# Optimization experiments

Hardware: AMD Instinct MI355X
Metric: run time of the kernel (lower is better)

Reference implementation:

```python
"""One inference step (1 layer) of a hybrid decoder: parallel DSA-style sparse attention branch and LFM2-style short gated convolution branch, merged by per-channel sigmoid gates, followed by a squared-ReLU MLP.

The layer is applied to two request groups that share every weight:
  (i)  prompt: x_prompt (BATCH, SEQ, D_MODEL), positions 0..SEQ-1, causal.
  (ii) sample: x_sample (DEC_BATCH, DEC_SEQ, D_MODEL), positions PAST_LEN..PAST_LEN+DEC_SEQ-1,
       reading a paged K/V/indexer-key cache of PAST_LEN past rows plus a conv buffer.

Cache / state inputs:
  cache_k     (DEPTH, N_POOL, PAGE_SIZE, N_HEADS, HEAD_DIM)  paged attention keys
  cache_v     (DEPTH, N_POOL, PAGE_SIZE, N_HEADS, HEAD_DIM)  paged attention values
  cache_kidx  (DEPTH, N_POOL, PAGE_SIZE, IDX_DIM)            paged indexer keys
  state_conv  (DEPTH, DEC_BATCH, CONV_K-1, CONV_WIDTH)      last 2 conv-input rows
  page_table  (DEC_BATCH, N_PAGES) int32, N_PAGES = PAST_LEN // PAGE_SIZE,
              N_POOL = (DEC_BATCH * N_PAGES * 5) // 4.

Returned tuple:
  y_prompt        (BATCH, SEQ, D_MODEL)
  y_sample        (DEC_BATCH, DEC_SEQ, D_MODEL)
  k_prompt        (DEPTH, BATCH, SEQ, N_HEADS, HEAD_DIM)
  v_prompt        (DEPTH, BATCH, SEQ, N_HEADS, HEAD_DIM)
  kidx_prompt     (DEPTH, BATCH, SEQ, IDX_DIM)
  conv_prompt     (DEPTH, BATCH, CONV_K-1, CONV_WIDTH)
  k_sample        (DEPTH, DEC_BATCH, DEC_SEQ, N_HEADS, HEAD_DIM)
  v_sample        (DEPTH, DEC_BATCH, DEC_SEQ, N_HEADS, HEAD_DIM)
  kidx_sample     (DEPTH, DEC_BATCH, DEC_SEQ, IDX_DIM)
  conv_sample     (DEPTH, DEC_BATCH, CONV_K-1, CONV_WIDTH)
"""
import math
import jax, jax.numpy as jnp
from jax import lax

D_MODEL = 2048
BATCH = 4
SEQ = 2048
DEPTH = 1
DEC_BATCH = 8
DEC_SEQ = 4
PAST_LEN = 16384
PAGE_SIZE = 128

N_HEADS = 8
HEAD_DIM = 128
ATTN_WIDTH = N_HEADS * HEAD_DIM
IDX_HEADS = 16
IDX_DIM = 64
TOPK_MAX = 256
CONV_WIDTH = D_MODEL // 2
CONV_K = 3
D_FF = 4 * D_MODEL
N_BUCKETS = 32
MAX_DISTANCE = 128
Q_BLOCK = 64
EPS = 1e-6
SPLITS = (ATTN_WIDTH, ATTN_WIDTH, ATTN_WIDTH,
          IDX_HEADS * IDX_DIM, IDX_DIM, IDX_HEADS,
          CONV_WIDTH, CONV_WIDTH, CONV_WIDTH,
          D_MODEL, D_MODEL)
N_IN = sum(SPLITS)


def rmsnorm(x, g):
    xf = x.astype(jnp.float32)
    y = xf * lax.rsqrt(jnp.mean(xf * xf, axis=-1, keepdims=True) + EPS)
    return (y * g.astype(jnp.float32)).astype(x.dtype)


def rel_bucket(n):
    n = jnp.maximum(n, 0)
    max_exact = N_BUCKETS // 2
    nf = jnp.maximum(n, max_exact).astype(jnp.float32)
    large = max_exact + (jnp.log(nf / max_exact) / math.log(MAX_DISTANCE / max_exact)
                         * (N_BUCKETS - max_exact)).astype(jnp.int32)
    large = jnp.minimum(large, N_BUCKETS - 1)
    return jnp.where(n < max_exact, n, large)


def split_proj(h, w_in):
    B, T = h.shape[:2]
    p = h @ w_in
    pieces, off = [], 0
    for w in SPLITS:
        pieces.append(p[..., off:off + w])
        off += w
    q, k, v, qi, ki, wi, cx, cb, cc, ga, gb = pieces
    q = q.reshape(B, T, N_HEADS, HEAD_DIM)
    k = k.reshape(B, T, N_HEADS, HEAD_DIM)
    v = v.reshape(B, T, N_HEADS, HEAD_DIM)
    qi = qi.reshape(B, T, IDX_HEADS, IDX_DIM)
    return q, k, v, qi, ki, wi, cx, cb, cc, ga, gb


def indexer_topk(qi, wi, ki, q_pos, topk):
    s = jnp.einsum('bthd,bsd->bths', qi.astype(jnp.float32), ki.astype(jnp.float32)) * (IDX_DIM ** -0.5)
    score = jnp.einsum('bths,bth->bts', jax.nn.relu(s), wi.astype(jnp.float32) * (IDX_HEADS ** -0.5))
    key_pos = jnp.arange(ki.shape[1])
    adm = key_pos[None, None, :] <= q_pos[None, :, None]
    score = jnp.where(adm, score, -jnp.inf)
    _, idx = lax.top_k(score, topk)
    valid = idx <= q_pos[None, :, None]
    return idx, valid


def sparse_attend(q, k_sel, v_sel, idx, valid, q_pos, rel_bias):
    logits = jnp.einsum('bthd,btkhd->bthk', q.astype(jnp.float32), k_sel.astype(jnp.float32)) * (HEAD_DIM ** -0.5)
    bias = rel_bias.astype(jnp.float32)[rel_bucket(q_pos[None, :, None] - idx)]
    logits = logits + jnp.moveaxis(bias, -1, 2)
    logits = jnp.where(valid[:, :, None, :], logits, -jnp.inf)
    p = jax.nn.softmax(logits, axis=-1)
    out = jnp.einsum('bthk,btkhd->bthd', p, v_sel.astype(jnp.float32))
    return out.astype(q.dtype)


def prompt_attention(q, k, v, qi, ki, wi, rel_bias):
    B, T = q.shape[:2]
    topk = min(TOPK_MAX, T // 4)
    nb = T // Q_BLOCK
    bidx = jnp.arange(B)[:, None, None]

    def block(args):
        qb, qib, wib, pos = args
        idx, valid = indexer_topk(qib, wib, ki, pos, topk)
        ks = k[bidx, idx]
        vs = v[bidx, idx]
        return sparse_attend(qb, ks, vs, idx, valid, pos, rel_bias)

    def to_blocks(a):
        return jnp.moveaxis(a.reshape((B, nb, Q_BLOCK) + a.shape[2:]), 1, 0)

    pos = jnp.arange(T).reshape(nb, Q_BLOCK)
    out = lax.map(block, (to_blocks(q), to_blocks(qi), to_blocks(wi), pos))
    return jnp.moveaxis(out, 0, 1).reshape(B, T, N_HEADS, HEAD_DIM)


def sample_attention(q, k_new, v_new, qi, ki_new, wi, cache_k, cache_v, cache_kidx, page_table, rel_bias):
    DB, T = q.shape[:2]
    n_pages = page_table.shape[1]
    ps = cache_k.shape[1]
    past = n_pages * ps
    topk = min(TOPK_MAX, (past + T) // 4)
    ki_past = cache_kidx[page_table].reshape(DB, past, IDX_DIM)
    ki_all = jnp.concatenate([ki_past.astype(ki_new.dtype), ki_new], axis=1)
    q_pos = past + jnp.arange(T)
    idx, valid = indexer_topk(qi, wi, ki_all, q_pos, topk)
    bidx = jnp.arange(DB)[:, None, None]
    in_past = (idx < past)[..., None, None]
    pidx = jnp.minimum(idx, past - 1)
    phys = page_table[bidx, pidx // ps]
    off = pidx % ps
    nidx = jnp.clip(idx - past, 0, T - 1)
    ks = jnp.where(in_past, cache_k[phys, off].astype(k_new.dtype), k_new[bidx, nidx])
    vs = jnp.where(in_past, cache_v[phys, off].astype(v_new.dtype), v_new[bidx, nidx])
    return sparse_attend(q, ks, vs, idx, valid, q_pos, rel_bias)


def causal_conv(u, prev, conv_w):
    T = u.shape[1]
    full = jnp.concatenate([prev.astype(u.dtype), u], axis=1)
    y = sum(conv_w[j] * full[:, j:j + T] for j in range(CONV_K))
    return y, full[:, -(CONV_K - 1):]


def mix_out(attn, conv_y, cb, ga, gb, w_pa, w_pb, w_o):
    B, T = attn.shape[:2]
    a = attn.reshape(B, T, ATTN_WIDTH) @ w_pa
    c = (cb * conv_y) @ w_pb
    m = jax.nn.sigmoid(ga) * a + jax.nn.sigmoid(gb) * c
    return m @ w_o


def mlp(h, w1, w2):
    return jnp.square(jax.nn.relu(h @ w1)) @ w2


def setup_inputs(seed: int = 0) -> dict:
    key = jax.random.key(seed)
    ks = jax.random.split(key, 20)
    n_pages = PAST_LEN // PAGE_SIZE
    n_pool = (DEC_BATCH * n_pages * 5) // 4
    nrm = lambda k, shape, scale: jax.random.normal(k, shape, jnp.float32) * scale
    page_table = jax.random.permutation(ks[0], n_pool)[:DEC_BATCH * n_pages].reshape(DEC_BATCH, n_pages).astype(jnp.int32)
    return {
        "x_prompt": nrm(ks[1], (BATCH, SEQ, D_MODEL), 1.0),
        "x_sample": nrm(ks[2], (DEC_BATCH, DEC_SEQ, D_MODEL), 1.0),
        "cache_k": nrm(ks[3], (DEPTH, n_pool, PAGE_SIZE, N_HEADS, HEAD_DIM), 1.0),
        "cache_v": nrm(ks[4], (DEPTH, n_pool, PAGE_SIZE, N_HEADS, HEAD_DIM), 1.0),
        "cache_kidx": nrm(ks[5], (DEPTH, n_pool, PAGE_SIZE, IDX_DIM), 1.0),
        "state_conv": nrm(ks[6], (DEPTH, DEC_BATCH, CONV_K - 1, CONV_WIDTH), 1.0),
        "page_table": page_table,
        "rel_bias": nrm(ks[7], (N_BUCKETS, N_HEADS), 0.1),
        "norm_mix_g": 1.0 + nrm(ks[8], (DEPTH, D_MODEL), 0.01),
        "w_in": nrm(ks[9], (DEPTH, D_MODEL, N_IN), D_MODEL ** -0.5),
        "conv_w": nrm(ks[10], (DEPTH, CONV_K, CONV_WIDTH), CONV_K ** -0.5),
        "w_pa": nrm(ks[11], (DEPTH, ATTN_WIDTH, D_MODEL), ATTN_WIDTH ** -0.5),
        "w_pb": nrm(ks[12], (DEPTH, CONV_WIDTH, D_MODEL), CONV_WIDTH ** -0.5),
        "w_o": nrm(ks[13], (DEPTH, D_MODEL, D_MODEL), D_MODEL ** -0.5),
        "norm_mlp_g": 1.0 + nrm(ks[14], (DEPTH, D_MODEL), 0.01),
        "w_mlp_in": nrm(ks[15], (DEPTH, D_MODEL, D_FF), D_MODEL ** -0.5),
        "w_mlp_out": nrm(ks[16], (DEPTH, D_FF, D_MODEL), D_FF ** -0.5),
        "norm_final_g": 1.0 + nrm(ks[17], (D_MODEL,), 0.01),
    }


def reference(x_prompt, x_sample, cache_k, cache_v, cache_kidx, state_conv, page_table, rel_bias,
              norm_mix_g, w_in, conv_w, w_pa, w_pb, w_o, norm_mlp_g, w_mlp_in, w_mlp_out, norm_final_g):
    xp, xs = x_prompt, x_sample
    kp_l, vp_l, kip_l, sp_l, ks_l, vs_l, kis_l, ss_l = [], [], [], [], [], [], [], []
    for l in range(DEPTH):
        hp = rmsnorm(xp, norm_mix_g[l])
        qp, kp, vp, qip, kip, wip, cxp, cbp, ccp, gap, gbp = split_proj(hp, w_in[l])
        ap = prompt_attention(qp, kp, vp, qip, kip, wip, rel_bias)
        up = ccp * cxp
        zero_prev = jnp.zeros((up.shape[0], CONV_K - 1, CONV_WIDTH), up.dtype)
        yconv_p, sp = causal_conv(up, zero_prev, conv_w[l])
        xp = xp + mix_out(ap, yconv_p, cbp, gap, gbp, w_pa[l], w_pb[l], w_o[l])
        xp = xp + mlp(rmsnorm(xp, norm_mlp_g[l]), w_mlp_in[l], w_mlp_out[l])
        hs = rmsnorm(xs, norm_mix_g[l])
        qs, kn, vn, qis, kin, wis, cxs, cbs, ccs, gas, gbs = split_proj(hs, w_in[l])
        a_s = sample_attention(qs, kn, vn, qis, kin, wis, cache_k[l], cache_v[l], cache_kidx[l], page_table, rel_bias)
        us = ccs * cxs
        yconv_s, ss = causal_conv(us, state_conv[l], conv_w[l])
        xs = xs + mix_out(a_s, yconv_s, cbs, gas, gbs, w_pa[l], w_pb[l], w_o[l])
        xs = xs + mlp(rmsnorm(xs, norm_mlp_g[l]), w_mlp_in[l], w_mlp_out[l])
        kp_l.append(kp); vp_l.append(vp); kip_l.append(kip); sp_l.append(sp)
        ks_l.append(kn); vs_l.append(vn); kis_l.append(kin); ss_l.append(ss)
    y_prompt = rmsnorm(xp, norm_final_g)
    y_sample = rmsnorm(xs, norm_final_g)
    k_prompt = jnp.stack(kp_l)
    v_prompt = jnp.stack(vp_l)
    kidx_prompt = jnp.stack(kip_l)
    conv_prompt = jnp.stack(sp_l)
    k_sample = jnp.stack(ks_l)
    v_sample = jnp.stack(vs_l)
    kidx_sample = jnp.stack(kis_l)
    conv_sample = jnp.stack(ss_l)
    return (y_prompt, y_sample, k_prompt, v_prompt, kidx_prompt, conv_prompt,
            k_sample, v_sample, kidx_sample, conv_sample)
```

## Files before the change

### kernel.hip

```cpp
#include <hip/hip_runtime.h>
#include <cstdio>
#include <cstdint>

#ifndef MK_N_LAUNCHES
#define MK_N_LAUNCHES 10
#endif

constexpr int T = 2048, NB = 4, MPR = NB * T;
constexpr int DB = 8, DT = 4, MS = DB * DT;
constexpr int MTOT = MPR + MS;
constexpr int MPAD = 8448;
constexpr int D = 2048, AW = 1024, CWD = 1024, FF = 8192, NH = 8, HD = 128, IH = 16, IDM = 64;
constexpr int NIN = 11344, NINP = 11520;
constexpr int PAST = 16384, PAGE = 128, NPAGES = 128, TOPK = 256;
constexpr float EPS = 1e-6f;
constexpr int SSTR = 16448;
constexpr int NKS = PAST + DT;
constexpr size_t OUT_Y = 0, OUT_YS = 16777216, OUT_K = 16842752, OUT_V = 25231360, OUT_KI = 33619968, OUT_CONV = 34144256,
                 OUT_KS = 34152448, OUT_VS = 34185216, OUT_KIS = 34217984, OUT_CONVS = 34220032;

#define GAS __attribute__((address_space(1)))
#define LAS __attribute__((address_space(3)))
typedef unsigned short bf16;
typedef unsigned v4u __attribute__((ext_vector_type(4)));
typedef unsigned v2u __attribute__((ext_vector_type(2)));
typedef float f32x4 __attribute__((ext_vector_type(4)));
typedef float f32x2 __attribute__((ext_vector_type(2)));
typedef float f32x16 __attribute__((ext_vector_type(16)));
typedef short bf16x8 __attribute__((ext_vector_type(8)));
typedef short s16x4 __attribute__((ext_vector_type(4)));
typedef GAS unsigned gu32;
typedef GAS unsigned long long gu64;
typedef unsigned long long u64;
#define RLX_AGENT __ATOMIC_RELAXED, __HIP_MEMORY_SCOPE_AGENT
#define LDS_WAIT() asm volatile("s_waitcnt lgkmcnt(0)" ::: "memory")
#define VM_WAIT() asm volatile("s_waitcnt vmcnt(0)" ::: "memory")

typedef __bf16 bf16x2_t __attribute__((ext_vector_type(2)));
__device__ __forceinline__ unsigned cvt_pk_bf16(float lo, float hi) { const f32x2 v = {lo, hi}; const bf16x2_t b = __builtin_convertvector(v, bf16x2_t); return __builtin_bit_cast(unsigned, b); }
__device__ __forceinline__ v4u pack8(f32x4 a, f32x4 b) { v4u w; w.x = cvt_pk_bf16(a[0], a[1]); w.y = cvt_pk_bf16(a[2], a[3]); w.z = cvt_pk_bf16(b[0], b[1]); w.w = cvt_pk_bf16(b[2], b[3]); return w; }
__device__ __forceinline__ float bf_lo(unsigned w) { return __uint_as_float(w << 16); }
__device__ __forceinline__ float bf_hi(unsigned w) { return __uint_as_float(w & 0xffff0000u); }
__device__ __forceinline__ float sigmoidf_(float v) { return __builtin_amdgcn_rcpf(1.0f + __builtin_amdgcn_exp2f(-1.4426950408889634f * v)); }

namespace pg8 {
#define PG8_LAS __attribute__((address_space(3)))
typedef unsigned short bf16_t;
typedef short bf16x8 __attribute__((ext_vector_type(8)));
typedef float f32x4 __attribute__((ext_vector_type(4)));
typedef unsigned u32x4 __attribute__((ext_vector_type(4)));
constexpr int BM = 256, BK = 64, HALF = 128, HTB = HALF * BK * 2  , STAGE_BYTES = 8 * HTB, NXCD = 8, WGM = 8;

__host__ __device__ __forceinline__ int lds_byte(int r, int c) { const int st = (r >> 4) * 2 + (c >> 5), rr = r & 15, cc = c & 31, ob = rr * 64 + cc * 2; return st * 1024 + (ob ^ (((ob >> 9) & 1) << 5)); }
__host__ __device__ __forceinline__ void stage_rc(int b, int& R, int& C) { const int st = b / 1024, sb = b % 1024, swz = sb ^ (((sb >> 9) & 1) << 5); R = (st >> 1) * 16 + swz / 64; C = (st & 1) * 32 + (swz % 64) / 2; }
__host__ __device__ __forceinline__ int perm32(int rho) { const int n = rho >> 4, i = rho & 15; return 8 * (i >> 2) + 4 * n + (i & 3); }

struct Unit { int pm, pn, seg; };
struct Gemm { const bf16_t* A0; const bf16_t* B0; const bf16_t* A1; const bf16_t* B1; int K; };

struct StaticOrder {
    int nM, nN, nwg, G, c, nseg;
    __host__ __device__ void init(int M, int N, int G_, int c_, int nseg_ = 1) { nM = M / BM; nN = N / BM; nwg = nM * nN; G = G_; c = c_; nseg = nseg_; }
    __host__ __device__ bool next(int i, Unit& u) const {
        const int ii = i / nseg; u.seg = i - ii * nseg;
        const long L = (long)ii * G + c; if (L >= nwg) return false;
        int wgid = (int)L; { const int q = nwg / NXCD, r = nwg % NXCD, xcd = wgid % NXCD, off = wgid / NXCD; wgid = (xcd < r ? xcd * (q + 1) : r * (q + 1) + (xcd - r) * q) + off; }
        const int nig = WGM * nN, gid = wgid / nig, fm = gid * WGM, gsz = (nM - fm) < WGM ? (nM - fm) : WGM;
        u.pm = fm + ((wgid % nig) % gsz); u.pn = (wgid % nig) / gsz; return true;
    }
    __device__ __forceinline__ void a_ready(const Unit&) const {}
    __device__ __forceinline__ void done(const Unit&) const {}
};
template <class Epi, class Sched, bool ALIGN_EPI = false, bool SP2 = false>
__device__ __forceinline__ void gemm_phase(PG8_LAS unsigned char* lds, const Gemm g, const Sched& S, const Epi& E) {
    const int tid = threadIdx.x, wid = __builtin_amdgcn_readfirstlane(tid >> 6), lane = tid & 63, wr = wid >> 2, wc = wid & 3, fr = lane & 15, fq = lane >> 4;
    const int K = g.K, nt = K / BK;
    unsigned voffA[2], voffB[2];
#pragma unroll
    for (int i = 0; i < 2; ++i) { int R, C; stage_rc(tid * 16 + i * 8192, R, C); const int Rb = Epi::PERM ? ((R & ~31) + perm32(R & 31)) : R;
        voffA[i] = (unsigned)(R * K + C) * 2u; voffB[i] = (unsigned)(Rb * K + C) * 2u; }
    const size_t kstep = (size_t)(BK * 2);
    const size_t hstep = (size_t)HALF * K * 2;
    const size_t tstep = 2 * hstep;
    const unsigned ldsw = (unsigned)wid * 1024u;
    const int aoff = lds_byte(wr * 64 + fr, fq * 8), boff = lds_byte(wc * 32 + fr, fq * 8);
#define PG8_SA(b, h) (((b) * 2 + (h)) * HTB)
#define PG8_SB(b, h) ((4 + (b) * 2 + (h)) * HTB)
#define PG8_STAGE(bufoff, gbase, voff) do { _Pragma("unroll") for (int _i = 0; _i < 2; ++_i) \
        __builtin_amdgcn_global_load_lds((const unsigned*)((const char*)(gbase) + (voff)[_i]), (PG8_LAS unsigned*)(lds + (bufoff) + ldsw + _i * 8192), 16, 0, 0); } while (0)
#define PG8_LDA(dst, b, h) do { _Pragma("unroll") for (int m = 0; m < 4; ++m) _Pragma("unroll") for (int k = 0; k < 2; ++k) dst[m][k] = *(const PG8_LAS bf16x8*)(lds + PG8_SA(b, h) + aoff + m * 2048 + k * 1024); } while (0)
#define PG8_LDB(dst, b, h) do { _Pragma("unroll") for (int n = 0; n < 2; ++n) _Pragma("unroll") for (int k = 0; k < 2; ++k) dst[n][k] = *(const PG8_LAS bf16x8*)(lds + PG8_SB(b, h) + boff + n * 2048 + k * 1024); } while (0)
#define PG8_MMA(ai, bj, At, Bt) do { __builtin_amdgcn_s_setprio(1); _Pragma("unroll") for (int m = 0; m < 4; ++m) _Pragma("unroll") for (int n = 0; n < 2; ++n) _Pragma("unroll") for (int k = 0; k < 2; ++k) \
        acc[ai][bj][m][n] = __builtin_amdgcn_mfma_f32_16x16x32_bf16(Bt[n][k], At[m][k], acc[ai][bj][m][n], 0, 0, 0); __builtin_amdgcn_s_setprio(0); } while (0)
#define PG8_WAIT_V(n) asm volatile("s_waitcnt vmcnt(" #n ")" ::: "memory")
#define PG8_WAIT_L(n) asm volatile("s_waitcnt lgkmcnt(" #n ")" ::: "memory")
#define PG8_BAR __builtin_amdgcn_s_barrier()
#define PG8_SCHED __builtin_amdgcn_sched_barrier(0)
    Unit cur, nxt; int ui = 0;
    if (!S.next(0, cur)) return;
    f32x4 acc[2][2][4][2];
#pragma unroll
    for (int a = 0; a < 2; ++a)
#pragma unroll
        for (int b = 0; b < 2; ++b)
#pragma unroll
            for (int m = 0; m < 4; ++m)
#pragma unroll
                for (int n = 0; n < 2; ++n) acc[a][b][m][n] = (f32x4){0.f, 0.f, 0.f, 0.f};
    bf16x8 At[4][2], B0[2][2], B1[2][2];
    const char* cA = (const char*)(cur.seg ? g.A1 : g.A0) + (size_t)cur.pm * tstep; const char* cB = (const char*)(cur.seg ? g.B1 : g.B0) + (size_t)cur.pn * tstep;
    S.a_ready(cur);
    if constexpr (SP2) {
        PG8_STAGE(PG8_SB(0, 0), cB, voffB); PG8_STAGE(PG8_SB(0, 1), cB + hstep, voffB); PG8_STAGE(PG8_SA(0, 0), cA, voffA); PG8_STAGE(PG8_SA(0, 1), cA + hstep, voffA);
        if (wr == 1) PG8_BAR;
        PG8_WAIT_V(2); PG8_BAR;
        PG8_STAGE(PG8_SB(1, 0), cB + kstep, voffB); PG8_STAGE(PG8_SA(1, 0), cA + kstep, voffA); PG8_STAGE(PG8_SB(1, 1), cB + hstep + kstep, voffB);
        PG8_WAIT_V(6); PG8_BAR;
    } else {
        PG8_STAGE(PG8_SB(0, 0), cB, voffB); PG8_STAGE(PG8_SA(0, 0), cA, voffA); PG8_STAGE(PG8_SB(0, 1), cB + hstep, voffB); PG8_STAGE(PG8_SA(0, 1), cA + hstep, voffA);
        if (wr == 1) PG8_BAR;
        PG8_WAIT_V(4); PG8_BAR;
        PG8_STAGE(PG8_SB(1, 0), cB + kstep, voffB); PG8_STAGE(PG8_SA(1, 0), cA + kstep, voffA); PG8_STAGE(PG8_SB(1, 1), cB + hstep + kstep, voffB);
        PG8_WAIT_V(6); PG8_BAR;
    }
    for (;;) {
        const bool has_next = S.next(ui + 1, nxt);
        const char* nA = has_next ? (const char*)(nxt.seg ? g.A1 : g.A0) + (size_t)nxt.pm * tstep : cA; const char* nB = has_next ? (const char*)(nxt.seg ? g.B1 : g.B0) + (size_t)nxt.pn * tstep : cB;
        for (int t = 0; t < nt; t += 2) {
            const bool last = (t == nt - 2);
            const char* a1 = cA + (size_t)(t + 1) * kstep;
            const char* a2 = last ? nA : cA + (size_t)(t + 2) * kstep; const char* b2 = last ? nB : cB + (size_t)(t + 2) * kstep;
            const char* a3 = a2 + kstep; const char* b3 = b2 + kstep;
            if (last && has_next) S.a_ready(nxt);
            if constexpr (SP2) {
            PG8_LDB(B0, 0, 0); PG8_LDB(B1, 0, 1); PG8_SCHED; PG8_LDA(At, 0, 0); PG8_STAGE(PG8_SA(1, 1), a1 + hstep, voffA);
            PG8_WAIT_V(8); PG8_WAIT_L(0); PG8_BAR; PG8_MMA(0, 0, At, B0); PG8_MMA(0, 1, At, B1); PG8_BAR; PG8_SCHED;
            PG8_LDA(At, 0, 1); PG8_STAGE(PG8_SB(0, 0), b2, voffB); PG8_STAGE(PG8_SB(0, 1), b2 + hstep, voffB); PG8_STAGE(PG8_SA(0, 0), a2, voffA);
            PG8_WAIT_V(8); PG8_WAIT_L(0); PG8_BAR; PG8_MMA(1, 0, At, B0); PG8_MMA(1, 1, At, B1); PG8_BAR; PG8_SCHED;
            PG8_LDB(B0, 1, 0); PG8_LDB(B1, 1, 1); PG8_SCHED; PG8_LDA(At, 1, 0); PG8_STAGE(PG8_SA(0, 1), a2 + hstep, voffA);
            PG8_WAIT_V(8); PG8_WAIT_L(0); PG8_BAR; PG8_MMA(0, 0, At, B0); PG8_MMA(0, 1, At, B1); PG8_BAR; PG8_SCHED;
            PG8_LDA(At, 1, 1); PG8_STAGE(PG8_SB(1, 0), b3, voffB); PG8_STAGE(PG8_SB(1, 1), b3 + hstep, voffB); PG8_STAGE(PG8_SA(1, 0), a3, voffA);
            PG8_WAIT_V(8); PG8_WAIT_L(0); PG8_BAR; PG8_MMA(1, 0, At, B0); PG8_MMA(1, 1, At, B1); PG8_BAR; PG8_SCHED;
            } else {
            PG8_LDB(B0, 0, 0); PG8_SCHED; PG8_LDA(At, 0, 0); PG8_STAGE(PG8_SA(1, 1), a1 + hstep, voffA);
            PG8_WAIT_L(8); PG8_BAR; PG8_WAIT_L(0); PG8_MMA(0, 0, At, B0); PG8_BAR; PG8_SCHED;
            PG8_LDB(B1, 0, 1); PG8_STAGE(PG8_SB(0, 0), b2, voffB);
            PG8_BAR; PG8_WAIT_L(0); PG8_MMA(0, 1, At, B1); PG8_BAR;
            PG8_LDA(At, 0, 1); PG8_STAGE(PG8_SA(0, 0), a2, voffA);
            PG8_BAR; PG8_WAIT_L(0); PG8_MMA(1, 0, At, B0); PG8_BAR; PG8_SCHED;
            PG8_STAGE(PG8_SB(0, 1), b2 + hstep, voffB);
            PG8_WAIT_V(6); PG8_BAR; PG8_MMA(1, 1, At, B1); PG8_BAR;
            PG8_LDB(B0, 1, 0); PG8_SCHED; PG8_LDA(At, 1, 0); PG8_STAGE(PG8_SA(0, 1), a2 + hstep, voffA);
            PG8_WAIT_L(8); PG8_BAR; PG8_WAIT_L(0); PG8_MMA(0, 0, At, B0); PG8_BAR; PG8_SCHED;
            PG8_LDB(B1, 1, 1); PG8_STAGE(PG8_SB(1, 0), b3, voffB);
            PG8_BAR; PG8_WAIT_L(0); PG8_MMA(0, 1, At, B1); PG8_BAR;
            PG8_LDA(At, 1, 1); PG8_STAGE(PG8_SA(1, 0), a3, voffA);
            PG8_BAR; PG8_WAIT_L(0); PG8_MMA(1, 0, At, B0); PG8_BAR; PG8_SCHED;
            PG8_STAGE(PG8_SB(1, 1), b3 + hstep, voffB);
            PG8_WAIT_V(6); PG8_BAR; PG8_MMA(1, 1, At, B1); PG8_BAR;
            }
        }
        if constexpr (ALIGN_EPI) { if (wr == 0) PG8_BAR; }
        if constexpr (!Epi::AFTER_DRAIN) { E(acc, cur, wr, wc, fr, fq); S.done(cur); }
        if (!has_next) break;
        if (Epi::NSEG == 1 || cur.seg == Epi::NSEG - 1) {
#pragma unroll
        for (int a = 0; a < 2; ++a)
#pragma unroll
            for (int b = 0; b < 2; ++b)
#pragma unroll
                for (int m = 0; m < 4; ++m)
#pragma unroll
                    for (int n = 0; n < 2; ++n) acc[a][b][m][n] = (f32x4){0.f, 0.f, 0.f, 0.f};
        }
        cur = nxt; cA = nA; cB = nB; ++ui;
        if constexpr (ALIGN_EPI) { if (wr == 1) PG8_BAR; }
    }
    PG8_WAIT_V(0);
    if constexpr (!ALIGN_EPI) { if (wr == 0) PG8_BAR; }
    PG8_BAR;
    if constexpr (Epi::AFTER_DRAIN) { E.fused(acc, cur, wr, wc, fr, fq, lds, wid, lane); S.done(cur); }
#undef PG8_SA
#undef PG8_SB
#undef PG8_STAGE
#undef PG8_LDA
#undef PG8_LDB
#undef PG8_MMA
#undef PG8_WAIT_V
#undef PG8_WAIT_L
#undef PG8_BAR
#undef PG8_SCHED
}
}
#define PG8_SP2 true
#define PG8_ALIGN true

using pg8::Unit;
#define EPI_ROWS(...) _Pragma("unroll") for (int ai = 0; ai < 2; ++ai) _Pragma("unroll") for (int m = 0; m < 4; ++m) { const int rl = 128 * ai + 64 * wr + 16 * m + fr; const int row = u.pm * 256 + rl; (void)row; \
    _Pragma("unroll") for (int bj = 0; bj < 2; ++bj) { const int c8 = 128 * bj + 32 * wc + 8 * fq; f32x4 v0 = acc[ai][bj][m][0], v1 = acc[ai][bj][m][1]; (void)c8; __VA_ARGS__ } }

struct EpiInProj {
    static constexpr bool PERM = true, AFTER_DRAIN = false; static constexpr int NSEG = 1;
    float* out; bf16 *QH, *KH, *VH, *QI, *KIB, *CXB, *SGA, *SGB; float *WI, *QS;
    __device__ __forceinline__ void operator()(f32x4 (&acc)[2][2][4][2], const Unit& u, int wr, int wc, int fr, int fq) const {
        const int pn = u.pn; const bool samp = (u.pm == 32);
        if (pn < 12) {
            const int which = pn >> 2, cb0 = (pn & 3) * 256;
            bf16* HB = QH + (size_t)which * ((size_t)MPR * AW);
            float* op = out + (which == 1 ? OUT_K : OUT_V); float* qs_or_out = out + (which == 1 ? OUT_KS : OUT_VS); if (which == 0) qs_or_out = QS;
            EPI_ROWS({
                const int col = cb0 + c8;
                if (!samp) {
                    const int b = row >> 11, t = row & 2047, h = col >> 7, d = col & 127;
                    *(v4u*)(HB + ((size_t)((b * NH + h) * T + t)) * HD + d) = pack8(v0, v1);
                    if (which) { float* o = op + (size_t)row * AW + col; *(f32x4*)o = v0; *(f32x4*)(o + 4) = v1; }
                } else if (rl < MS) {
                    float* o = qs_or_out + (size_t)rl * AW + col; *(f32x4*)o = v0; *(f32x4*)(o + 4) = v1;
                }
            })
        } else if (pn < 16) {
            const int cb0 = (pn - 12) * 256;
            EPI_ROWS({ if (!samp || rl < MS) *(v4u*)(QI + (size_t)row * 1024 + cb0 + c8) = pack8(v0, v1); })
        } else if (pn == 16) {
            EPI_ROWS({
                if (bj == 0 && (!samp || rl < MS)) {
                    if (wc < 2) { float* o = samp ? out + OUT_KIS + (size_t)rl * IDM + c8 : out + OUT_KI + (size_t)row * IDM + c8; *(f32x4*)o = v0; *(f32x4*)(o + 4) = v1;
                                  *(v4u*)(KIB + (size_t)row * IDM + c8) = pack8(v0, v1); }
                    else if (wc == 2 && fq < 2) { float* o = WI + (size_t)row * IH + 8 * fq; *(f32x4*)o = v0 * 0.03125f; *(f32x4*)(o + 4) = v1 * 0.03125f; }
                }
            })
        } else if (pn < 29) {
            const int sg = (pn - 17) >> 2, cb0 = ((pn - 17) & 3) * 256;
            bf16* P = CXB + (size_t)sg * MPAD * CWD;
            EPI_ROWS({ if (!samp || rl < MS) *(v4u*)(P + (size_t)row * CWD + cb0 + c8) = pack8(v0, v1); })
        } else {
            const bool isb = pn >= 37; const int cb0 = (pn - (isb ? 37 : 29)) * 256; bf16* P = isb ? SGB : SGA;
            EPI_ROWS({ if (!samp || rl < MS) {
                const f32x4 s0 = {sigmoidf_(v0[0]), sigmoidf_(v0[1]), sigmoidf_(v0[2]), sigmoidf_(v0[3])}, s1 = {sigmoidf_(v1[0]), sigmoidf_(v1[1]), sigmoidf_(v1[2]), sigmoidf_(v1[3])};
                *(v4u*)(P + (size_t)row * D + cb0 + c8) = pack8(s0, s1); } })
        }
    }
};

struct EpiMix {
    static constexpr bool PERM = true, AFTER_DRAIN = false; static constexpr int NSEG = 2;
    const bf16 *SGA, *SGB; bf16* MX;
    __device__ __forceinline__ void operator()(f32x4 (&acc)[2][2][4][2], const Unit& u, int wr, int wc, int fr, int fq) const {
        const int cb0 = u.pn * 256;
        if (u.seg == 0) {
            EPI_ROWS({
                const v4u a = *(const v4u*)(SGA + (size_t)row * D + cb0 + c8), b = *(const v4u*)(SGB + (size_t)row * D + cb0 + c8);
                f32x4 r0, r1;
                r0[0] = bf_lo(a.x) * __builtin_amdgcn_rcpf(bf_lo(b.x)); r0[1] = bf_hi(a.x) * __builtin_amdgcn_rcpf(bf_hi(b.x)); r0[2] = bf_lo(a.y) * __builtin_amdgcn_rcpf(bf_lo(b.y)); r0[3] = bf_hi(a.y) * __builtin_amdgcn_rcpf(bf_hi(b.y));
                r1[0] = bf_lo(a.z) * __builtin_amdgcn_rcpf(bf_lo(b.z)); r1[1] = bf_hi(a.z) * __builtin_amdgcn_rcpf(bf_hi(b.z)); r1[2] = bf_lo(a.w) * __builtin_amdgcn_rcpf(bf_lo(b.w)); r1[3] = bf_hi(a.w) * __builtin_amdgcn_rcpf(bf_hi(b.w));
                acc[ai][bj][m][0] = v0 * r0; acc[ai][bj][m][1] = v1 * r1;
            })
        } else {
            EPI_ROWS({
                const v4u b = *(const v4u*)(SGB + (size_t)row * D + cb0 + c8);
                const f32x4 g0 = {bf_lo(b.x), bf_hi(b.x), bf_lo(b.y), bf_hi(b.y)}, g1 = {bf_lo(b.z), bf_hi(b.z), bf_lo(b.w), bf_hi(b.w)};
                *(v4u*)(MX + (size_t)row * D + cb0 + c8) = pack8(v0 * g0, v1 * g1);
            })
        }
    }
};

__device__ __forceinline__ void ssq_add(float* ssq, int row, float s, int fq) {
    s += __shfl_xor(s, 16); s += __shfl_xor(s, 32);
    if (fq == 0) atomicAdd(ssq + row, s);
}

struct EpiWo {
    static constexpr bool PERM = true, AFTER_DRAIN = false; static constexpr int NSEG = 1;
    const float *xp, *xs; float* X2; bf16* XB; float* SSQ;
    __device__ __forceinline__ void operator()(f32x4 (&acc)[2][2][4][2], const Unit& u, int wr, int wc, int fr, int fq) const {
        const int cb0 = u.pn * 256; const bool samp = (u.pm == 32);
#pragma unroll
        for (int ai = 0; ai < 2; ++ai)
#pragma unroll
            for (int m = 0; m < 4; ++m) { const int rl = 128 * ai + 64 * wr + 16 * m + fr; const int row = u.pm * 256 + rl; float s = 0.f;
                const bool valid = !samp || rl < MS; const float* xr = samp ? xs + (size_t)(rl & (MS - 1)) * D : xp + (size_t)row * D;
#pragma unroll
                for (int bj = 0; bj < 2; ++bj) { const int c = cb0 + 128 * bj + 32 * wc + 8 * fq;
                    f32x4 a0 = *(const f32x4*)(xr + c), a1 = *(const f32x4*)(xr + c + 4);
                    if (!valid) { a0 = (f32x4){0.f, 0.f, 0.f, 0.f}; a1 = a0; }
                    const f32x4 v0 = acc[ai][bj][m][0] + a0, v1 = acc[ai][bj][m][1] + a1;
                    *(f32x4*)(X2 + (size_t)row * D + c) = v0; *(f32x4*)(X2 + (size_t)row * D + c + 4) = v1;
                    *(v4u*)(XB + (size_t)row * D + c) = pack8(v0, v1);
                    s += (v0[0] * v0[0] + v0[1] * v0[1]) + (v0[2] * v0[2] + v0[3] * v0[3]) + (v1[0] * v1[0] + v1[1] * v1[1]) + (v1[2] * v1[2] + v1[3] * v1[3]); }
                ssq_add(SSQ, row, s, fq); }
    }
};

struct EpiUp {
    static constexpr bool PERM = true, AFTER_DRAIN = false; static constexpr int NSEG = 1;
    const float* SSQ; bf16* HID;
    __device__ __forceinline__ void operator()(f32x4 (&acc)[2][2][4][2], const Unit& u, int wr, int wc, int fr, int fq) const {
        const int cb0 = u.pn * 256;
#pragma unroll
        for (int ai = 0; ai < 2; ++ai)
#pragma unroll
            for (int m = 0; m < 4; ++m) { const int rl = 128 * ai + 64 * wr + 16 * m + fr; const int row = u.pm * 256 + rl;
                const float rs = __builtin_amdgcn_rsqf(__hip_atomic_load(SSQ + row, RLX_AGENT) * (1.0f / D) + EPS);
#pragma unroll
                for (int bj = 0; bj < 2; ++bj) { const int c = cb0 + 128 * bj + 32 * wc + 8 * fq;
                    f32x4 v0 = acc[ai][bj][m][0] * rs, v1 = acc[ai][bj][m][1] * rs;
#pragma unroll
                    for (int j = 0; j < 4; ++j) { const float a = fmaxf(v0[j], 0.f), b = fmaxf(v1[j], 0.f); v0[j] = a * a; v1[j] = b * b; }
                    *(v4u*)(HID + (size_t)row * FF + c) = pack8(v0, v1); } }
    }
};

struct EpiDown {
    static constexpr bool PERM = true, AFTER_DRAIN = false; static constexpr int NSEG = 1;
    const float* X2; float* out; float* SSQ;
    __device__ __forceinline__ void operator()(f32x4 (&acc)[2][2][4][2], const Unit& u, int wr, int wc, int fr, int fq) const {
        const int cb0 = u.pn * 256; const bool samp = (u.pm == 32);
#pragma unroll
        for (int ai = 0; ai < 2; ++ai)
#pragma unroll
            for (int m = 0; m < 4; ++m) { const int rl = 128 * ai + 64 * wr + 16 * m + fr; const int row = u.pm * 256 + rl; float s = 0.f;
                const bool valid = !samp || rl < MS; float* orow = samp ? out + OUT_YS + (size_t)(rl & (MS - 1)) * D : out + OUT_Y + (size_t)row * D;
#pragma unroll
                for (int bj = 0; bj < 2; ++bj) { const int c = cb0 + 128 * bj + 32 * wc + 8 * fq;
                    const f32x4 v0 = acc[ai][bj][m][0] + *(const f32x4*)(X2 + (size_t)row * D + c), v1 = acc[ai][bj][m][1] + *(const f32x4*)(X2 + (size_t)row * D + c + 4);
                    if (valid) { *(f32x4*)(orow + c) = v0; *(f32x4*)(orow + c + 4) = v1; }
                    s += (v0[0] * v0[0] + v0[1] * v0[1]) + (v0[2] * v0[2] + v0[3] * v0[3]) + (v1[0] * v1[0] + v1[1] * v1[1]) + (v1[2] * v1[2] + v1[3] * v1[3]); }
                ssq_add(SSQ, row, s, fq); }
    }
};
#define XB_TMO      128
#define XB_XCNT(j)  (256  + 64 * (j))
#define XB_XSUB(j)  (1280 + 64 * (j))
#define XB_XGEN(j)  (2304 + 64 * (j))
#define XB_TOP      3328
#define XB_TOPGEN   3392
#define XCD_BAR_WORDS 3456
#define XB_SPIN_CAP (1u << 18)

__device__ __forceinline__ unsigned xb_ld(unsigned* p)              { return __hip_atomic_load(p, __ATOMIC_RELAXED, __HIP_MEMORY_SCOPE_AGENT); }
__device__ __forceinline__ unsigned xb_add(unsigned* p, unsigned v) { return __hip_atomic_fetch_add(p, v, __ATOMIC_RELAXED, __HIP_MEMORY_SCOPE_AGENT); }
__device__ __forceinline__ unsigned xb_xcc_id() { return (unsigned)__builtin_amdgcn_s_getreg((3 << 11) | 20) & 0xFu; }
#define XB_SPIN(cond, bar) do { unsigned _sp = 0; while (cond) { __builtin_amdgcn_s_sleep(1); \
    if ((++_sp & 255u) == 0u) { if (xb_ld(&(bar)[XB_TMO])) break; if (_sp > XB_SPIN_CAP) { atomicAdd(&(bar)[XB_TMO], 1u); break; } } } } while (0)

struct XcdBarrier {
    unsigned* bar; unsigned x;
    volatile LAS unsigned* st;
};

__device__ __forceinline__ XcdBarrier xcd_barrier_post(unsigned* bar, volatile LAS unsigned* st) {
    XcdBarrier b; b.bar = bar; b.x = xb_xcc_id(); b.st = st;
    if (threadIdx.x == 0) (void)xb_add(&bar[XB_XCNT(b.x)], 1u);
    return b;
}
__device__ __forceinline__ void xcd_barrier_complete(unsigned* bar, unsigned x, unsigned& nloc, unsigned& nx) {
    const unsigned G = gridDim.x * gridDim.y * gridDim.z;
    unsigned sum, cnt, mine, sp = 0u;
    for (;;) {
        sum = 0u; cnt = 0u; mine = 0u;
#pragma unroll
        for (unsigned j = 0; j < 16; ++j) { const unsigned c = xb_ld(&bar[XB_XCNT(j)]); sum += c; cnt += (c > 0u) ? 1u : 0u; mine = (j == x) ? c : mine; }
        if (sum == G) break;
        __builtin_amdgcn_s_sleep(1);
        if ((++sp & 255u) == 0u) { if (xb_ld(&bar[XB_TMO])) break; if (sp > XB_SPIN_CAP) { atomicAdd(&bar[XB_TMO], 1u); break; } }
    }
    nloc = mine > 0u ? mine : 1u; nx = cnt > 0u ? cnt : 1u;
}

__device__ __forceinline__ void xcd_barrier(const XcdBarrier& b) {
    asm volatile("s_waitcnt vmcnt(0)" ::: "memory");
    __syncthreads();
    if (threadIdx.x == 0) {
        unsigned* bar = b.bar;
        __builtin_amdgcn_s_waitcnt(0);
        unsigned nloc = b.st[0], nx = b.st[1];
        if (nloc == 0u) { xcd_barrier_complete(bar, b.x, nloc, nx); b.st[0] = nloc; b.st[1] = nx; }
        const unsigned old = xb_add(&bar[XB_XSUB(b.x)], 1u);
        const unsigned gen = old / nloc;
        if (old + 1u == (gen + 1u) * nloc) {
            __builtin_amdgcn_fence(__ATOMIC_RELEASE, "agent");
            asm volatile("s_waitcnt vmcnt(0)" ::: "memory");
            const unsigned og = xb_add(&bar[XB_TOP], 1u);
            const unsigned tg = og / nx;
            if (og + 1u == (tg + 1u) * nx) xb_add(&bar[XB_TOPGEN], 1u);
            else XB_SPIN(xb_ld(&bar[XB_TOPGEN]) == tg, bar);
            __builtin_amdgcn_fence(__ATOMIC_ACQUIRE, "agent");
            xb_add(&bar[XB_XGEN(b.x)], 1u);
            asm volatile("s_waitcnt vmcnt(0)" ::: "memory");
        } else {
            XB_SPIN(xb_ld(&bar[XB_XGEN(b.x)]) == gen, bar);
            __builtin_amdgcn_fence(__ATOMIC_ACQUIRE, "agent");
            asm volatile("s_waitcnt vmcnt(0)" ::: "memory");
        }
    }
    __syncthreads();
}
namespace att {
constexpr int D = 128;
constexpr float THR = 8.f;
constexpr bool WSKIP = false;
constexpr int OSTR = 1024;
constexpr int STRIP_OFF = 69632, STRIP_N = 2368;
typedef unsigned short bf16;
constexpr float SCALE = 0.08838834764831845f;
constexpr int NW = 8, QBLK = 32, KVBLK = 64, QB = NW * QBLK;
constexpr int SHM_V = KVBLK * D * 2, SHM_K = KVBLK * D * 2;
constexpr int LDS_BYTES = 2 * SHM_V + 2 * SHM_K + NW * 64 * 4;

typedef short bf16x8 __attribute__((ext_vector_type(8)));
typedef short s16x4 __attribute__((ext_vector_type(4)));
typedef float f32x16 __attribute__((ext_vector_type(16)));
typedef float f32x4 __attribute__((ext_vector_type(4)));
typedef unsigned u32x4 __attribute__((ext_vector_type(4)));
template <class A, class Bt> struct same_t { static constexpr bool v = false; };
template <class A> struct same_t<A, A> { static constexpr bool v = true; };

#define KSWZ(row, colB) ((row) * 256 + ((colB) ^ (((row) & 7) << 4)))
#define SBAR() __builtin_amdgcn_sched_barrier(0)
__device__ __forceinline__ int v_st(int k, int c) { const int kk = (k & ~0xC) | ((k & 4) << 1) | ((k & 8) >> 1); return ((kk >> 3) * 4 + (c >> 5)) * 512 + ((kk & 7) * 32 + (c & 31)) * 2; }
__device__ __forceinline__ int v_rd_base(int lane) { return ((lane & 3) << 3) | (((lane >> 2) & 3) << 6) | (((lane >> 4) & 1) << 5) | (((lane >> 5) & 1) << 8); }
constexpr int v_rd_off(int d0, int ks, int half) { return d0 * 512 + ks * 4096 + half * 2048; }
__device__ __forceinline__ int crow(int r, int hi) { return (r & 3) + 8 * (r >> 2) + 4 * hi; }
__device__ __forceinline__ unsigned cvtpk(float lo, float hi) {
    unsigned r; asm volatile("v_cvt_pk_bf16_f32 %0, %1, %2" : "=v"(r) : "v"(lo), "v"(hi)); return r;
}
__device__ __forceinline__ bf16x8 pack8(f32x4 a, f32x4 b) {
    u32x4 w = {cvtpk(a[0], a[1]), cvtpk(a[2], a[3]), cvtpk(b[0], b[1]), cvtpk(b[2], b[3])};
    return *reinterpret_cast<bf16x8*>(&w);
}
template <class T> __device__ __forceinline__ bf16x8 load8(const T* p) {
    if constexpr (same_t<T, float>::v) { return pack8(*(const f32x4*)p, *(const f32x4*)(p + 4)); }
    else { return *reinterpret_cast<const bf16x8*>(p); }
}
__device__ __forceinline__ void mask_tile(f32x16& p0, f32x16& p1, int dq, unsigned W) {
    const float NEG = -__builtin_inff();
#pragma unroll
    for (int r = 0; r < 16; ++r) {
        const int c = (r & 3) + 8 * (r >> 2);
        if ((unsigned)(dq - c) >= W) p0[r] = NEG;
        if ((unsigned)(dq - c - 32) >= W) p1[r] = NEG;
    }
}
__device__ __forceinline__ void mask_bias_tile(f32x16& p0, f32x16& p1, unsigned long long w, const __attribute__((address_space(3))) float* sp, int hi) {
    const float NEG = -__builtin_inff();
    const unsigned wl = (unsigned)w >> (4 * hi), wh = (unsigned)(w >> 32) >> (4 * hi);
#pragma unroll
    for (int r = 0; r < 16; ++r) { const int c = (r & 3) + 8 * (r >> 2);
        p0[r] = ((wl >> c) & 1u) ? p0[r] + sp[59 - c] : NEG;
        p1[r] = ((wh >> c) & 1u) ? p1[r] + sp[27 - c] : NEG; }
}
__device__ __forceinline__ void partialSM(f32x16& p0, f32x16& p1, float& m_reg, float& mn, float& alpha) {
    float pmax = p0[0]; for (int r = 1; r < 16; ++r) pmax = fmaxf(pmax, p0[r]); for (int r = 0; r < 16; ++r) pmax = fmaxf(pmax, p1[r]);
    { auto rr = __builtin_amdgcn_permlane32_swap(__float_as_uint(pmax), __float_as_uint(pmax), false, false);
      pmax = fmaxf(__uint_as_float(rr[0]), __uint_as_float(rr[1])); }
    constexpr float C2 = 1.4426950408889634f * SCALE;
    if (__builtin_expect(__all((pmax - m_reg) * SCALE <= THR), 1)) { mn = m_reg; alpha = 1.f; }
    else { mn = fmaxf(m_reg, pmax); alpha = __builtin_amdgcn_exp2f((m_reg - mn) * C2); m_reg = mn; }
    const float mnL = -mn * C2;
    for (int r = 0; r < 16; ++r) p0[r] = fmaf(p0[r], C2, mnL); for (int r = 0; r < 16; ++r) p1[r] = fmaf(p1[r], C2, mnL);
    for (int r = 0; r < 16; ++r) p0[r] = __builtin_amdgcn_exp2f(p0[r]);
}
__device__ __forceinline__ void finishSM(f32x16& p0, f32x16& p1, float alpha, float& l_reg, bf16x8& pa0, bf16x8& pa1, bf16x8& pa2, bf16x8& pa3) {
    for (int r = 0; r < 16; ++r) p1[r] = __builtin_amdgcn_exp2f(p1[r]);
    float ps = 0; for (int r = 0; r < 16; ++r) ps += p0[r]; for (int r = 0; r < 16; ++r) ps += p1[r];
    { auto rr = __builtin_amdgcn_permlane32_swap(__float_as_uint(ps), __float_as_uint(ps), false, false);
      ps = __uint_as_float(rr[0]) + __uint_as_float(rr[1]); }
    l_reg = l_reg * alpha + ps;
#define PK4(P, B_, OUT) do { unsigned a0 = cvtpk(P[B_+0], P[B_+1]), a1 = cvtpk(P[B_+2], P[B_+3]);                          \
        unsigned b0 = cvtpk(P[B_+4], P[B_+5]), b1 = cvtpk(P[B_+6], P[B_+7]);                                             \
        auto r0 = __builtin_amdgcn_permlane32_swap(a0, b0, false, false); auto r1 = __builtin_amdgcn_permlane32_swap(a1, b1, false, false); \
        u32x4 w = {r0[0], r1[0], r0[1], r1[1]}; OUT = *reinterpret_cast<bf16x8*>(&w); } while (0)
    PK4(p0, 0, pa0); PK4(p0, 8, pa1); PK4(p1, 0, pa2); PK4(p1, 8, pa3);
#undef PK4
}
template <int KB, bool SK>
__device__ __forceinline__ void qkt(f32x16& p0, f32x16& p1, const char* K_lds, int r32, int hi, const bf16x8* qr, bool act) {
    if (SK && !act) { const float NEG = -__builtin_inff();
#pragma unroll
        for (int r = 0; r < 16; ++r) { p0[r] = NEG; p1[r] = NEG; } return; }
    p0 = f32x16{}; p1 = f32x16{};
    const char* kb[4];
#pragma unroll
    for (int dd = 0; dd < 4; ++dd) kb[dd] = K_lds + KB * SHM_K + KSWZ(r32, (dd * 16 + hi * 8) * 2);
#pragma unroll
    for (int d0 = 0; d0 < 8; ++d0) { const char* a = kb[d0 & 3] + (d0 >> 2) * 128;
        bf16x8 b0 = *reinterpret_cast<const bf16x8*>(a);
        bf16x8 b1 = *reinterpret_cast<const bf16x8*>(a + 32 * 256);
        p0 = __builtin_amdgcn_mfma_f32_32x32x16_bf16(b0, qr[d0], p0, 0, 0, 0);
        p1 = __builtin_amdgcn_mfma_f32_32x32x16_bf16(b1, qr[d0], p1, 0, 0, 0); }
}
template <int VB, bool SK>
__device__ __forceinline__ void pv_tile(f32x16* o, int vb0, bf16x8 pa0, bf16x8 pa1, bf16x8 pa2, bf16x8 pa3, bool act) {
    if (SK && !act) return;
#define TRRD(dst, off) asm volatile("ds_read_b64_tr_b16 %0, %1 offset:%2" : "=&v"(dst) : "v"(vb0), "i"(off) : "memory")
#define PV_D0(d0) do { s16x4 l0, l1, l2, l3, h0, h1, h2, h3; constexpr int b_ = VB * SHM_V + v_rd_off(d0, 0, 0);     \
        TRRD(l0, b_); TRRD(h0, b_ + 2048); TRRD(l1, b_ + 4096); TRRD(h1, b_ + 6144); TRRD(l2, b_ + 8192); TRRD(h2, b_ + 10240); TRRD(l3, b_ + 12288); TRRD(h3, b_ + 14336); \
        asm volatile("s_waitcnt lgkmcnt(0)" ::: "memory"); SBAR();                 \
        o[d0] = __builtin_amdgcn_mfma_f32_32x32x16_bf16(pa0, (bf16x8){l0[0], l0[1], l0[2], l0[3], h0[0], h0[1], h0[2], h0[3]}, o[d0], 0, 0, 0);   \
        o[d0] = __builtin_amdgcn_mfma_f32_32x32x16_bf16(pa1, (bf16x8){l1[0], l1[1], l1[2], l1[3], h1[0], h1[1], h1[2], h1[3]}, o[d0], 0, 0, 0);   \
        o[d0] = __builtin_amdgcn_mfma_f32_32x32x16_bf16(pa2, (bf16x8){l2[0], l2[1], l2[2], l2[3], h2[0], h2[1], h2[2], h2[3]}, o[d0], 0, 0, 0);   \
        o[d0] = __builtin_amdgcn_mfma_f32_32x32x16_bf16(pa3, (bf16x8){l3[0], l3[1], l3[2], l3[3], h3[0], h3[1], h3[2], h3[3]}, o[d0], 0, 0, 0); } while (0)
    PV_D0(0); PV_D0(1); PV_D0(2); PV_D0(3);
#undef PV_D0
#undef TRRD
}

template <class TIn, class TOut> struct BlockRef { const TIn* Q; const TIn* K; const TIn* V; TOut* O; int P0; const unsigned long long* MW; };
template <class TIn> struct Seam {
    bf16x8 qr[8];
    bf16x8 st_v0, st_v1, st_k0, st_k1; f32x4 sf0, sf1, sf2, sf3;
    f32x4 tq[16];
};
__device__ __forceinline__ int swa_jlo(int P0, int W) { const int lowk = P0 - W + 1; return lowk > 0 ? lowk / KVBLK : 0; }
#define ROW(p, k0, rr) ((p) + (size_t)((k0) + (rr)) * D + sc)
#define VMW() asm volatile("s_waitcnt vmcnt(0)" ::: "memory")
#define VMWN(n) asm volatile("s_waitcnt vmcnt(%0)" :: "i"(n) : "memory")
#define SLOAD_H(Kp, Vp, k0) do { S.st_v0 = load8<TIn>(ROW(Vp, k0, sr)); S.st_v1 = load8<TIn>(ROW(Vp, k0, 32 + sr));              \
                         S.st_k0 = load8<TIn>(ROW(Kp, k0, sr)); S.st_k1 = load8<TIn>(ROW(Kp, k0, 32 + sr)); } while (0)
#define SWRITE_HK(bf) do { *(bf16x8*)(K_lds + (bf) * SHM_K + kws) = S.st_k0; *(bf16x8*)(K_lds + (bf) * SHM_K + kws + 32 * 256) = S.st_k1; } while (0)
#define SWRITE_HV(bf) do { *(bf16x8*)(V_lds + (bf) * SHM_V + vst0) = S.st_v0; *(bf16x8*)(V_lds + (bf) * SHM_V + vst1) = S.st_v1; } while (0)
#define SWRITE_H(bf) do { SWRITE_HV(bf); SWRITE_HK(bf); } while (0)
#define SLOAD_F(p, k0) do { S.sf0 = *(const f32x4*)ROW(p, k0, sr); S.sf1 = *(const f32x4*)(ROW(p, k0, sr) + 4);                \
                            S.sf2 = *(const f32x4*)ROW(p, k0, 32 + sr); S.sf3 = *(const f32x4*)(ROW(p, k0, 32 + sr) + 4); } while (0)
#define SWRITE_KF(bf) do { *(bf16x8*)(K_lds + (bf) * SHM_K + kws) = pack8(S.sf0, S.sf1); *(bf16x8*)(K_lds + (bf) * SHM_K + kws + 32 * 256) = pack8(S.sf2, S.sf3); } while (0)
#define SWRITE_VF(bf) do { *(bf16x8*)(V_lds + (bf) * SHM_V + vst0) = pack8(S.sf0, S.sf1); *(bf16x8*)(V_lds + (bf) * SHM_V + vst1) = pack8(S.sf2, S.sf3); } while (0)
template <class TIn, class TOut>
__device__ __forceinline__ void causal_swa_prime(const BlockRef<TIn, TOut>& cur, int W, char* lds, Seam<TIn>& S) {
    constexpr bool F32 = same_t<TIn, float>::v;
    const int tid = threadIdx.x, wid = __builtin_amdgcn_readfirstlane(tid >> 6), lane = tid & 63, r32 = lane & 31, hi = lane >> 5;
    const int sr = tid >> 4, sc = (tid & 15) * 8, kws = KSWZ(sr, sc * 2); char* K_lds = lds + 2 * SHM_V;
    const int kb0 = swa_jlo(cur.P0, W) * KVBLK;
    for (int d0 = 0; d0 < 8; ++d0) S.qr[d0] = load8<TIn>(cur.Q + (size_t)(wid * QBLK + r32) * D + d0 * 16 + hi * 8);
    if constexpr (F32) { SLOAD_F((const float*)cur.K, kb0); VMW(); SWRITE_KF(0); SBAR(); SLOAD_F((const float*)cur.V, kb0); }
    else { SLOAD_H(cur.K, cur.V, kb0); VMW(); SWRITE_HK(0); }
    __syncthreads();
}
template <class TIn, class TOut>
__device__ __forceinline__ void causal_swa_block(const BlockRef<TIn, TOut>& cur, const BlockRef<TIn, TOut>& nxt, int skv, int W, char* lds, __attribute__((address_space(3))) unsigned char* lds_base3, Seam<TIn>& S) {
    constexpr bool F32 = same_t<TIn, float>::v;
    const int tid = threadIdx.x, wid = __builtin_amdgcn_readfirstlane(tid >> 6), lane = tid & 63, r32 = lane & 31, hi = lane >> 5;
    const int j_lo = swa_jlo(cur.P0, W);
    int j_hi = (cur.P0 + QB - 1) / KVBLK + 1; if (j_hi > skv / KVBLK) j_hi = skv / KVBLK;
    const int NT = j_hi - j_lo;
    const int kbn = swa_jlo(nxt.P0, W) * KVBLK;
    const int qlo = cur.P0 + wid * QBLK, qm = qlo + r32 - 4 * hi;
    char* V_lds = lds; char* K_lds = lds + 2 * SHM_V;
    float* ws = (float*)(lds + 2 * SHM_V + 2 * SHM_K) + wid * 64; float* li_l = ws, * al_l = ws + 32;
    float m_reg = -1e30f, l_reg = 0; f32x16 o[4] = {};
    const int sr = tid >> 4, sc = (tid & 15) * 8, vst0 = v_st(sr, sc), vst1 = v_st(32 + sr, sc), kws = KSWZ(sr, sc * 2);
    const int vb0 = (int)(uintptr_t)V_lds + v_rd_base(lane);
    const TIn* Kh = cur.K; const TIn* Vh = cur.V;
#define RESC(a) do { if (__any((a) < 1.f)) { if (hi == 0) al_l[r32] = (a); asm volatile("s_waitcnt lgkmcnt(0)" ::: "memory");              \
                     for (int d_ = 0; d_ < 4; ++d_) for (int r = 0; r < 16; ++r) o[d_][r] *= al_l[crow(r, hi)]; } } while (0)
#define KBASE(t) ((j_lo + (t)) * KVBLK)
#define ACT(t) (KBASE(t) <= qlo + QBLK - 1 && KBASE(t) + KVBLK - 1 >= qlo - W + 1)
#define LDW(t) (cur.MW[(size_t)(wid * QBLK + r32) * 32 + j_lo + (t)])
#define MASKT(P0_, P1_, W_, t) do { const int kb_ = KBASE(t); mask_bias_tile(P0_, P1_, W_, strip + (qm - kb_ - 59 + 256), hi); } while (0)
    constexpr int NQL = F32 ? 16 : 8;
    constexpr bool SK = WSKIP && !F32;
#define SEAM_K0() do { VMWN(NQL); if constexpr (F32) { SWRITE_KF(0); SBAR(); SLOAD_F((const float*)nxt.V, kbn); } else { SWRITE_HK(0); } SBAR(); } while (0)
    f32x16 pA0, pA1, pB0, pB1; float mnA, mnB, alA, alB; bf16x8 pa0, pa1, pa2, pa3;
    const __attribute__((address_space(3))) float* strip = (const __attribute__((address_space(3))) float*)(lds_base3 + STRIP_OFF);
    unsigned long long wA = LDW(0), wB = NT > 1 ? LDW(1) : 0ull;
    if constexpr (F32) { VMW(); SWRITE_VF(0); SBAR(); } else { SWRITE_HV(0); SBAR(); }
    if (NT > 1) { if constexpr (F32) SLOAD_F((const float*)Kh, KBASE(1)); else SLOAD_H(Kh, Vh, KBASE(1)); }
    SBAR(); qkt<0, SK>(pA0, pA1, K_lds, r32, hi, S.qr, ACT(0));
    if constexpr (F32) { if (NT > 1) { VMW(); SWRITE_KF(1); SBAR(); SLOAD_F((const float*)Vh, KBASE(1)); } }
    MASKT(pA0, pA1, wA, 0); partialSM(pA0, pA1, m_reg, mnA, alA);
    if (NT > 1) { VMW(); if constexpr (F32) { SWRITE_VF(1); SBAR(); if (NT > 2) SLOAD_F((const float*)Kh, KBASE(2)); } else SWRITE_H(1); }
    __syncthreads();
#define HALF_STEP(PX0, PX1, mnX, alX, PY0, PY1, alY, WX, WY, t, KB, VB, SB) do {                                                      \
        if ((t) + 1 < NT) WY = LDW((t) + 1);                                                                                  \
        SBAR(); qkt<KB, SK>(PX0, PX1, K_lds, r32, hi, S.qr, ACT(t));                                             \
        finishSM(PY0, PY1, alY, l_reg, pa0, pa1, pa2, pa3); SBAR();                                                           \
        if ((t) + 1 < NT) { if constexpr (F32) { VMW(); SWRITE_KF(SB); SBAR(); SLOAD_F((const float*)Vh, KBASE((t) + 1)); }  \
                            else { SLOAD_H(Kh, Vh, KBASE((t) + 1)); } SBAR(); }                                               \
        pv_tile<VB, SK>(o, vb0, pa0, pa1, pa2, pa3, ACT((t) - 1)); MASKT(PX0, PX1, WX, (t)); partialSM(PX0, PX1, m_reg, mnX, alX);                                        \
        __syncthreads();                                                                                                      \
        if ((t) + 1 < NT) { VMW(); if constexpr (F32) { SWRITE_VF(SB); SBAR(); if ((t) + 2 < NT) SLOAD_F((const float*)Kh, KBASE((t) + 2)); } \
                            else { SWRITE_H(SB); } }                                                                          \
        RESC(alX); __syncthreads(); } while (0)
    for (int t = 1; t + 1 < NT; t += 2) {
        HALF_STEP(pB0, pB1, mnB, alB, pA0, pA1, alA, wB, wA, t, 1, 0, 0);
        HALF_STEP(pA0, pA1, mnA, alA, pB0, pB1, alB, wA, wB, t + 1, 0, 1, 1);
    }
    const bool even = (NT & 1) == 0;
    if (even) { SBAR(); qkt<1, SK>(pB0, pB1, K_lds, r32, hi, S.qr, ACT(NT - 1)); SBAR(); }
#define QROW(e) (nxt.Q + (size_t)(wid * QBLK + r32) * D + ((e) >> 1) * 16 + hi * 8 + ((e) & 1) * 4)
    if constexpr (F32) { SLOAD_F((const float*)nxt.K, kbn); SBAR();
#pragma unroll
        for (int e = 0; e < 8; ++e) S.tq[e] = *(const f32x4*)QROW(e); }
    else { SLOAD_H(nxt.K, nxt.V, kbn); SBAR();
#pragma unroll
        for (int d0 = 0; d0 < 8; ++d0) S.qr[d0] = load8<TIn>(nxt.Q + (size_t)(wid * QBLK + r32) * D + d0 * 16 + hi * 8); }
    SBAR();
    finishSM(pA0, pA1, alA, l_reg, pa0, pa1, pa2, pa3); SBAR();
    if constexpr (F32) {
#pragma unroll
        for (int e = 8; e < 16; ++e) S.tq[e] = *(const f32x4*)QROW(e); SBAR(); }
#undef QROW
    pv_tile<0, SK>(o, vb0, pa0, pa1, pa2, pa3, ACT(even ? NT - 2 : NT - 1));
    if (even) { MASKT(pB0, pB1, wB, NT - 1); partialSM(pB0, pB1, m_reg, mnB, alB); __syncthreads(); RESC(alB);
        finishSM(pB0, pB1, alB, l_reg, pa0, pa1, pa2, pa3); SBAR(); pv_tile<1, SK>(o, vb0, pa0, pa1, pa2, pa3, ACT(NT - 1)); }
    SBAR(); SEAM_K0();
    if (hi == 0) li_l[r32] = l_reg; asm volatile("s_waitcnt lgkmcnt(0)" ::: "memory");
    float rli[16];
#pragma unroll
    for (int r = 0; r < 16; ++r) rli[r] = __builtin_amdgcn_rcpf(li_l[crow(r, hi)]);
    TOut* Ow = cur.O + (size_t)(wid * QBLK) * OSTR;
#pragma unroll
    for (int r = 0; r < 16; ++r) { const int orow = crow(r, hi);
#pragma unroll
        for (int d0 = 0; d0 < 4; ++d0) { const float v = o[d0][r] * rli[r];
            if constexpr (same_t<TOut, float>::v) { Ow[(size_t)orow * OSTR + d0 * 32 + r32] = v; }
            else { const float vn = __shfl_xor(v, 1);
                   if ((r32 & 1) == 0) *(unsigned*)(Ow + (size_t)orow * OSTR + d0 * 32 + r32) = cvtpk(v, vn); } } }
    if constexpr (F32) {
#pragma unroll
        for (int d0 = 0; d0 < 8; ++d0) S.qr[d0] = pack8(S.tq[2 * d0], S.tq[2 * d0 + 1]); }
    __syncthreads();
#undef RESC
#undef KBASE
#undef ACT
#undef MASKT
#undef LDW
#undef SEAM_K0
#undef HALF_STEP
}
#undef ROW
#undef VMW
#undef VMWN
#undef SLOAD_H
#undef SWRITE_HK
#undef SWRITE_HV
#undef SWRITE_H
#undef SLOAD_F
#undef SWRITE_KF
#undef SWRITE_VF

}

constexpr int NWAVES = 8;
constexpr int NPH = 10;
constexpr int N_LAUNCHES = MK_N_LAUNCHES;
static_assert(N_LAUNCHES == 1 || N_LAUNCHES == NPH, "MK_N_LAUNCHES is 1 or 10");
constexpr int RING_OFF = 0, RING_BYTES = 131072;
constexpr int LDSCTL_OFF = RING_BYTES, MISC_OFF = LDSCTL_OFF + 320;
constexpr int LDS_BYTES = 147456;
static_assert(MISC_OFF + 128 <= LDS_BYTES, "LDS map");

constexpr size_t MiB = 1u << 20;
constexpr size_t al1(size_t x) { return (x + MiB - 1) / MiB * MiB; }
constexpr size_t WS_CTL = 0, CTL_ZERO_BYTES = 1 * MiB;
constexpr size_t WS_WINT = 2 * MiB;
constexpr size_t WS_WPAT = WS_WINT + al1((size_t)NINP * D * 2);
constexpr size_t WS_WPBT = WS_WPAT + al1((size_t)D * AW * 2);
constexpr size_t WS_WOT  = WS_WPBT + al1((size_t)D * CWD * 2);
constexpr size_t WS_W1T  = WS_WOT  + al1((size_t)D * D * 2);
constexpr size_t WS_W2T  = WS_W1T  + al1((size_t)FF * D * 2);
constexpr size_t WS_H    = WS_W2T  + al1((size_t)D * FF * 2);
constexpr size_t WS_QH   = WS_H    + al1((size_t)MPAD * D * 2);
constexpr size_t WS_KH   = WS_QH   + al1((size_t)MPR * AW * 2);
constexpr size_t WS_VH   = WS_KH   + al1((size_t)MPR * AW * 2);
constexpr size_t WS_QI   = WS_VH   + al1((size_t)MPR * AW * 2);
static_assert(WS_KH - WS_QH == (size_t)MPR * AW * 2 && WS_VH - WS_KH == (size_t)MPR * AW * 2, "QH | KH | VH contiguous");
constexpr size_t WS_KIB  = WS_QI   + al1((size_t)MPAD * 1024 * 2);
constexpr size_t WS_WI   = WS_KIB  + al1((size_t)MPAD * IDM * 2);
constexpr size_t WS_CXB  = WS_WI   + al1((size_t)MPAD * IH * 4);
constexpr size_t WS_SGA  = WS_CXB  + al1((size_t)3 * MPAD * CWD * 2);
constexpr size_t WS_SGB  = WS_SGA  + al1((size_t)MPAD * D * 2);
constexpr size_t WS_MASK = WS_SGB  + al1((size_t)MPAD * D * 2);
constexpr size_t WS_ATT  = WS_MASK + al1((size_t)MPR * 32 * 8);
constexpr size_t WS_CBY  = WS_ATT  + al1((size_t)MPAD * AW * 2);
constexpr size_t WS_MX   = WS_CBY  + al1((size_t)MPAD * CWD * 2);
constexpr size_t WS_X2   = WS_MX   + al1((size_t)MPAD * D * 2);
constexpr size_t WS_XB   = WS_X2   + al1((size_t)MPAD * D * 4);
constexpr size_t WS_HID  = WS_XB   + al1((size_t)MPAD * D * 2);
constexpr size_t WS_QS   = WS_HID  + al1((size_t)MPAD * FF * 2);
constexpr size_t WS_SSC  = WS_QS   + al1((size_t)MS * AW * 4);
constexpr size_t WS_SEL  = WS_SSC  + al1((size_t)MS * SSTR * 4);
constexpr size_t WS_END  = WS_SEL  + al1((size_t)MS * TOPK * 4);
constexpr int CW_TMO = 0, CW_CODE = 1;
constexpr int CW_BAR = 4096;
constexpr int CW_SSQ1 = 16384, CW_SSQ2 = 32768;
static_assert((CW_SSQ2 + MPAD) * 4 <= (int)CTL_ZERO_BYTES && CW_BAR + 3456 <= CW_SSQ1 && CW_SSQ1 + MPAD <= CW_SSQ2, "CTL map");

struct Frame {
    LAS unsigned char* lds;
    volatile LAS unsigned* MISC;
    gu32* ctl;
    int tid, lane, wave, vcu, G;
};

__device__ __forceinline__ float wave_sum(float v) {
#pragma unroll
    for (int o = 1; o < 64; o <<= 1) v += __shfl_xor(v, o);
    return v;
}

template <int MODE>
__device__ __forceinline__ void p0_transpose_item(const float* W, int K, int Nsrc, int Ndst, bf16* WT, const float* g, LAS float* scr, int item, int lane) {
    const int nblk = Ndst / 32, kb = item / nblk, nb = item % nblk, k0 = 64 * kb, n0 = 32 * nb;
    const int n = n0 + (lane & 31);
    int src = n; if (MODE == 1) src = n < 4176 ? n : (n >= 4352 ? n - 176 : -1);
#pragma unroll 8
    for (int i = 0; i < 32; ++i) { const int kk = 2 * i + (lane >> 5); float v = 0.f; if (src >= 0) v = W[(size_t)(k0 + kk) * Nsrc + src]; if (MODE == 2) v *= g[k0 + kk]; scr[kk * 33 + (lane & 31)] = v; }
    LDS_WAIT(); asm volatile("" ::: "memory");
    const int c = lane & 7;
#pragma unroll
    for (int j = 0; j < 4; ++j) { const int nn = (lane >> 3) + 8 * j; const LAS float* s = scr + (8 * c) * 33 + nn;
        v4u o; o.x = cvt_pk_bf16(s[0 * 33], s[1 * 33]); o.y = cvt_pk_bf16(s[2 * 33], s[3 * 33]); o.z = cvt_pk_bf16(s[4 * 33], s[5 * 33]); o.w = cvt_pk_bf16(s[6 * 33], s[7 * 33]);
        *(GAS v4u*)(WT + (size_t)(n0 + nn) * K + k0 + 8 * c) = o; }
    LDS_WAIT(); asm volatile("" ::: "memory");
}
__device__ __forceinline__ void rms_row_to_bf16(const float* xrow, const float* g, bf16* orow, int lane) {
    const GAS f32x4* xr = (const GAS f32x4*)xrow + lane; const GAS f32x4* gr = (const GAS f32x4*)g + lane;
    f32x4 v[8]; float s = 0.f;
#pragma unroll
    for (int j = 0; j < 8; ++j) { v[j] = xr[64 * j]; s += (v[j].x * v[j].x + v[j].y * v[j].y) + (v[j].z * v[j].z + v[j].w * v[j].w); }
    const float rs = 1.0f / sqrtf(wave_sum(s) * (1.0f / D) + EPS);
    GAS v2u* o8 = (GAS v2u*)orow + lane;
#pragma unroll
    for (int j = 0; j < 8; ++j) { const f32x4 gg = gr[64 * j]; v2u w; w.x = cvt_pk_bf16(v[j].x * rs * gg.x, v[j].y * rs * gg.y); w.y = cvt_pk_bf16(v[j].z * rs * gg.z, v[j].w * rs * gg.w); o8[64 * j] = w; }
}
struct P0Args { const float *xp, *xs, *gmix, *win, *wpa, *wpb, *wo, *gmlp, *w1, *w2; bf16 *WinT, *WpaT, *WpbT, *WoT, *W1T, *W2T, *H; };
__device__ __forceinline__ void p0_prologue(Frame& F, const P0Args& a) {
    LAS float* scr = (LAS float*)(F.lds + RING_OFF + F.wave * 16384);
    const int gw = F.vcu * NWAVES + F.wave, NGW = F.G * NWAVES;
    constexpr int I_IN = (D / 64) * (NINP / 32), I_PA = (AW / 64) * (D / 32), I_PB = (CWD / 64) * (D / 32), I_O = (D / 64) * (D / 32), I_1 = (D / 64) * (FF / 32), I_2 = (FF / 64) * (D / 32);
    constexpr int NITEMS = I_IN + I_PA + I_PB + I_O + I_1 + I_2;
    for (int it = gw; it < NITEMS; it += NGW) {
        int r = it;
        if (r < I_IN) { p0_transpose_item<1>(a.win, D, NIN, NINP, a.WinT, nullptr, scr, r, F.lane); continue; } r -= I_IN;
        if (r < I_PA) { p0_transpose_item<0>(a.wpa, AW, D, D, a.WpaT, nullptr, scr, r, F.lane); continue; } r -= I_PA;
        if (r < I_PB) { p0_transpose_item<0>(a.wpb, CWD, D, D, a.WpbT, nullptr, scr, r, F.lane); continue; } r -= I_PB;
        if (r < I_O)  { p0_transpose_item<0>(a.wo, D, D, D, a.WoT, nullptr, scr, r, F.lane); continue; } r -= I_O;
        if (r < I_1)  { p0_transpose_item<2>(a.w1, D, FF, FF, a.W1T, a.gmlp, scr, r, F.lane); continue; } r -= I_1;
        p0_transpose_item<0>(a.w2, FF, D, D, a.W2T, nullptr, scr, r, F.lane);
    }
    for (int m = gw; m < MPAD; m += NGW) {
        if (m < MPR) rms_row_to_bf16(a.xp + (size_t)m * D, a.gmix, a.H + (size_t)m * D, F.lane);
        else if (m < MTOT) rms_row_to_bf16(a.xs + (size_t)(m - MPR) * D, a.gmix, a.H + (size_t)m * D, F.lane);
        else { GAS v4u* o = (GAS v4u*)(a.H + (size_t)m * D) + F.lane;
#pragma unroll
            for (int j = 0; j < 4; ++j) o[64 * j] = (v4u){0u, 0u, 0u, 0u}; }
    }
}

__device__ __forceinline__ int rel_bucket(int n) {
    if (n < 16) return n < 0 ? 0 : n;
    int l = 16 + (int)(logf((float)n * (1.0f / 16.0f)) / 2.0794415416798357f * 16.0f);
    return l > 31 ? 31 : l;
}

__device__ __forceinline__ unsigned mono_key(float f) { const unsigned u = __float_as_uint(f); return (u & 0x80000000u) ? ~u : (u | 0x80000000u); }
__device__ __forceinline__ void idx_unit(LAS unsigned char* lds, const bf16* QI, const bf16* KIB, const float* WI, u64* MASKW, int b, int blk, int tid, int wid, int lane) {
    const int t0 = blk * 16 + 2 * wid, r = lane & 31, hf = lane >> 5;
    const int tokA = (r >> 2) & 1, headA = (r & 3) + 4 * (r >> 3);
    const bf16* qp = QI + (size_t)(b * T + t0 + tokA) * 1024 + headA * IDM + 8 * hf;
    bf16x8 af[4];
#pragma unroll
    for (int i = 0; i < 4; ++i) af[i] = *(const bf16x8*)(qp + 16 * i);
    const float* wp = WI + (size_t)(b * T + t0 + hf) * IH;
    f32x4 w4[4];
#pragma unroll
    for (int i = 0; i < 4; ++i) w4[i] = *(const f32x4*)(wp + 4 * i);
    const int nkeys = blk * 16 + 16, nch = (nkeys + 255) >> 8;
    const int ntw = ((t0 + 1) >> 5) + 1;
    const int tme = t0 + hf;
    unsigned skey[64];
    const bf16* kbase = KIB + (size_t)b * T * IDM;
    v4u st[4];
#pragma unroll
    for (int i = 0; i < 4; ++i) st[i] = *(const v4u*)(kbase + (size_t)(tid + 512 * i) * 8);
#pragma unroll
    for (int i = 0; i < 4; ++i) { const int p = tid + 512 * i, key = p >> 3, c16 = p & 7; *(LAS v4u*)(lds + key * 128 + ((c16 ^ (key & 7)) << 4)) = st[i]; }
    __syncthreads();
#pragma unroll
    for (int c = 0; c < 8; ++c) {
        if (c < nch) {
            if (c + 1 < nch) {
#pragma unroll
                for (int i = 0; i < 4; ++i) st[i] = *(const v4u*)(kbase + (size_t)(c + 1) * 256 * IDM + (size_t)(tid + 512 * i) * 8);
            }
            const LAS unsigned char* kb = lds + (c & 1) * 32768;
#pragma unroll
            for (int jt = 0; jt < 8; ++jt) { const int j = 8 * c + jt;
                if (j < ntw) {
                    const int kl = 32 * jt + r;
                    bf16x8 bfr[4];
#pragma unroll
                    for (int i = 0; i < 4; ++i) bfr[i] = *(const LAS bf16x8*)(kb + kl * 128 + (((2 * i + hf) ^ (kl & 7)) << 4));
                    f32x16 acc = {};
#pragma unroll
                    for (int i = 0; i < 4; ++i) acc = __builtin_amdgcn_mfma_f32_32x32x16_bf16(af[i], bfr[i], acc, 0, 0, 0);
                    float s0 = 0.f, s1 = 0.f;
#pragma unroll
                    for (int q = 0; q < 4; ++q) { s0 = fmaf(w4[q][0], fmaxf(acc[4 * q + 0], 0.f), s0); s1 = fmaf(w4[q][1], fmaxf(acc[4 * q + 1], 0.f), s1);
                                                  s0 = fmaf(w4[q][2], fmaxf(acc[4 * q + 2], 0.f), s0); s1 = fmaf(w4[q][3], fmaxf(acc[4 * q + 3], 0.f), s1); }
                    const int key = 32 * j + r;
                    skey[j] = key <= tme ? mono_key(s0 + s1) : 0u;
                } else skey[j] = 0u;
            }
            if (c + 1 < nch) {
#pragma unroll
                for (int i = 0; i < 4; ++i) { const int p = tid + 512 * i, key = p >> 3, c16 = p & 7; *(LAS v4u*)(lds + ((c + 1) & 1) * 32768 + key * 128 + ((c16 ^ (key & 7)) << 4)) = st[i]; }
            }
            __syncthreads();
        } else {
#pragma unroll
            for (int jt = 0; jt < 8; ++jt) skey[8 * c + jt] = 0u;
        }
    }
    unsigned prefix = 0u;
    if (t0 + 1 >= TOPK) {
        for (int bit = 31; bit >= 0; --bit) {
            const unsigned cand = prefix | (1u << bit);
            int cA = 0, cB = 0;
#pragma unroll
            for (int j = 0; j < 64; ++j) if (j < ntw) { const u64 mm = __ballot(skey[j] >= cand); cA += __popc((unsigned)mm); cB += __popc((unsigned)(mm >> 32)); }
            const int cnt = hf ? cB : cA;
            if (cnt >= TOPK) prefix = cand;
        }
    }
    const unsigned theta = (tme < TOPK) ? 1u : prefix;
    u64* mwA = MASKW + (size_t)(b * T + t0) * 32; u64* mwB = mwA + 32;
#pragma unroll
    for (int j2 = 0; j2 < 32; ++j2) {
        u64 m0 = 0, m1 = 0;
        if (2 * j2 < ntw) m0 = __ballot(skey[2 * j2] >= theta);
        if (2 * j2 + 1 < ntw) m1 = __ballot(skey[2 * j2 + 1] >= theta);
        const u64 wA = (m0 & 0xffffffffull) | (m1 << 32), wB = (m0 >> 32) | (m1 & 0xffffffff00000000ull);
        if (lane == 0) mwA[j2] = wA;
        if (lane == 32) mwB[j2] = wB;
    }
}

__device__ __forceinline__ void sidx_tile(const bf16x8 (&af)[2][4], const float* kr, bool f32src, const bf16* krb, const f32x4 (&w4)[2][4], float (&sc)[2], int hf) {
    bf16x8 bfr[4];
#pragma unroll
    for (int i = 0; i < 4; ++i) {
        if (f32src) { const f32x4 a = *(const f32x4*)(kr + 16 * i + 8 * hf), c = *(const f32x4*)(kr + 16 * i + 8 * hf + 4); const v4u p = pack8(a, c); bfr[i] = *(const bf16x8*)&p; }
        else bfr[i] = *(const bf16x8*)(krb + 16 * i + 8 * hf);
    }
#pragma unroll
    for (int pr = 0; pr < 2; ++pr) {
        f32x16 acc = {};
#pragma unroll
        for (int i = 0; i < 4; ++i) acc = __builtin_amdgcn_mfma_f32_32x32x16_bf16(af[pr][i], bfr[i], acc, 0, 0, 0);
        float s0 = 0.f, s1 = 0.f;
#pragma unroll
        for (int q = 0; q < 4; ++q) { s0 = fmaf(w4[pr][q][0], fmaxf(acc[4 * q + 0], 0.f), s0); s1 = fmaf(w4[pr][q][1], fmaxf(acc[4 * q + 1], 0.f), s1);
                                      s0 = fmaf(w4[pr][q][2], fmaxf(acc[4 * q + 2], 0.f), s0); s1 = fmaf(w4[pr][q][3], fmaxf(acc[4 * q + 3], 0.f), s1); }
        sc[pr] = s0 + s1;
    }
}
__device__ __forceinline__ void sidx_unit(const bf16* QI, const bf16* KIB, const float* WI, const float* ckidx, const int* ptab, float* SSC, int b, int chunk, int wid, int lane) {
    const int r = lane & 31, hf = lane >> 5;
    const int tokA = (r >> 2) & 1, headA = (r & 3) + 4 * (r >> 3);
    bf16x8 af[2][4]; f32x4 w4[2][4];
#pragma unroll
    for (int pr = 0; pr < 2; ++pr) {
        const bf16* qp = QI + (size_t)(MPR + b * DT + 2 * pr + tokA) * 1024 + headA * IDM + 8 * hf;
        const float* wp = WI + (size_t)(MPR + b * DT + 2 * pr + hf) * IH;
#pragma unroll
        for (int i = 0; i < 4; ++i) { af[pr][i] = *(const bf16x8*)(qp + 16 * i); w4[pr][i] = *(const f32x4*)(wp + 4 * i); }
    }
#pragma unroll
    for (int tl = 0; tl < 2; ++tl) {
        const int s = chunk * 512 + wid * 64 + tl * 32 + r;
        const int phys = ptab[b * NPAGES + (s >> 7)];
        const float* kr = ckidx + ((size_t)phys * PAGE + (s & 127)) * IDM;
        float sc[2];
        sidx_tile(af, kr, true, nullptr, w4, sc, hf);
        SSC[(size_t)(b * DT + hf) * SSTR + s] = sc[0];
        SSC[(size_t)(b * DT + 2 + hf) * SSTR + s] = sc[1];
    }
    if (chunk == 0 && wid == 0) {
        const int n = r < DT ? r : DT - 1;
        float sc[2];
        sidx_tile(af, nullptr, false, KIB + (size_t)(MPR + b * DT + n) * IDM, w4, sc, hf);
        if (r < DT) { SSC[(size_t)(b * DT + hf) * SSTR + PAST + r] = sc[0]; SSC[(size_t)(b * DT + 2 + hf) * SSTR + PAST + r] = sc[1]; }
    }
}

struct ConvArgs { const bf16* CXB; const float* convw; const float* sconv; bf16* CBY; float* out; };
__device__ __forceinline__ void unpack8(const v4u w, float (&f)[8]) { f[0] = bf_lo(w.x); f[1] = bf_hi(w.x); f[2] = bf_lo(w.y); f[3] = bf_hi(w.y); f[4] = bf_lo(w.z); f[5] = bf_hi(w.z); f[6] = bf_lo(w.w); f[7] = bf_hi(w.w); }
__device__ __forceinline__ void conv_items(Frame& F, const ConvArgs& a) {
    const bf16* CX = a.CXB; const bf16* CB = a.CXB + (size_t)MPAD * CWD; const bf16* CC = a.CXB + (size_t)2 * MPAD * CWD;
    const long gt = (long)F.vcu * 512 + F.tid, NGT = (long)F.G * 512;
    for (long it = gt; it < (long)MTOT * 128; it += NGT) {
        const int row = (int)(it >> 7), c0 = (int)(it & 127) * 8;
        float w0[8], w1[8], w2[8];
#pragma unroll
        for (int j = 0; j < 8; ++j) { w0[j] = a.convw[c0 + j]; w1[j] = a.convw[CWD + c0 + j]; w2[j] = a.convw[2 * CWD + c0 + j]; }
        float u[3][8];
        const bool samp = row >= MPR; const int tt = samp ? ((row - MPR) & (DT - 1)) : (row & (T - 1));
#pragma unroll
        for (int k = 0; k < 3; ++k) {
            const int ts = tt - 2 + k;
            if (ts >= 0) { float a8[8], b8[8]; unpack8(*(const v4u*)(CX + (size_t)(row - 2 + k) * CWD + c0), a8); unpack8(*(const v4u*)(CC + (size_t)(row - 2 + k) * CWD + c0), b8);
#pragma unroll
                for (int j = 0; j < 8; ++j) u[k][j] = a8[j] * b8[j]; }
            else if (samp) { const int bb = (row - MPR) >> 2; const float* sp = a.sconv + ((size_t)bb * 2 + (ts + 2)) * CWD + c0;
#pragma unroll
                for (int j = 0; j < 8; ++j) u[k][j] = sp[j]; }
            else {
#pragma unroll
                for (int j = 0; j < 8; ++j) u[k][j] = 0.f; }
        }
        float cb8[8]; unpack8(*(const v4u*)(CB + (size_t)row * CWD + c0), cb8);
        f32x4 y0, y1;
#pragma unroll
        for (int j = 0; j < 4; ++j) { y0[j] = cb8[j] * (w0[j] * u[0][j] + w1[j] * u[1][j] + w2[j] * u[2][j]); y1[j] = cb8[4 + j] * (w0[4 + j] * u[0][4 + j] + w1[4 + j] * u[1][4 + j] + w2[4 + j] * u[2][4 + j]); }
        *(v4u*)(a.CBY + (size_t)row * CWD + c0) = pack8(y0, y1);
        float* so = nullptr;
        if (!samp) { if (tt >= T - 2) so = a.out + OUT_CONV + ((size_t)(row >> 11) * 2 + (tt - (T - 2))) * CWD + c0; }
        else if (tt >= DT - 2) so = a.out + OUT_CONVS + ((size_t)((row - MPR) >> 2) * 2 + (tt - (DT - 2))) * CWD + c0;
        if (so) {
#pragma unroll
            for (int j = 0; j < 8; ++j) so[j] = u[2][j]; }
    }
}

__device__ __forceinline__ void ssel_unit(LAS unsigned char* lds, const float* SSC, int* SEL, int q, int tid, int wid, int lane) {
    LAS int* cw = (LAS int*)lds;
    const int tq = q & (DT - 1);
    unsigned v[33];
#pragma unroll
    for (int i = 0; i < 33; ++i) { const int idx = tid + 512 * i; unsigned k = 0u;
        if (idx < PAST || (idx < NKS && idx - PAST <= tq)) k = mono_key(SSC[(size_t)q * SSTR + idx]);
        v[i] = k; }
    unsigned prefix = 0u;
    for (int bit = 31; bit >= 0; --bit) {
        const unsigned cand = prefix | (1u << bit);
        int c = 0;
#pragma unroll
        for (int i = 0; i < 33; ++i) c += __popcll(__ballot(v[i] >= cand));
        const int par = bit & 1;
        if (lane == 0) cw[par * 8 + wid] = c;
        __syncthreads();
        int tot = 0;
#pragma unroll
        for (int w = 0; w < 8; ++w) tot += cw[par * 8 + w];
        if (tot >= TOPK) prefix = cand;
    }
    const unsigned theta = prefix;
    int mycnt = 0;
#pragma unroll
    for (int i = 0; i < 33; ++i) mycnt += __popcll(__ballot(v[i] >= theta));
    __syncthreads();
    if (lane == 0) cw[64 + wid] = mycnt;
    __syncthreads();
    int base = 0;
#pragma unroll
    for (int w = 0; w < 8; ++w) if (w < wid) base += cw[64 + w];
    const u64 ltmask = (1ull << lane) - 1ull;
#pragma unroll
    for (int i = 0; i < 33; ++i) { const u64 mm = __ballot(v[i] >= theta);
        if (v[i] >= theta) { const int pos = base + __popcll(mm & ltmask); if (pos < TOPK) SEL[q * TOPK + pos] = tid + 512 * i; }
        base += __popcll(mm); }
    __syncthreads();
}

struct SAttArgs { const float *QS, *knew, *vnew, *ck, *cv, *relb; const int *ptab, *SEL; bf16* ATT; };
__device__ __forceinline__ void satt_unit(LAS unsigned char* lds, const SAttArgs& a, int q, int h, int tid, int wid, int lane) {
    LAS float* lg = (LAS float*)lds;
    LAS float* red = lg + 256;
    LAS float* part = lg + 512;
    LAS int* rowoff = (LAS int*)(lg + 1024);
    const int b = q >> 2, tq = q & 3, qpos = PAST + tq;
    if (tid < TOPK) { const int s = a.SEL[q * TOPK + tid]; int ro;
        if (s < PAST) ro = a.ptab[b * NPAGES + (s >> 7)] * PAGE + (s & 127); else ro = -(1 + (s - PAST));
        rowoff[tid] = ro;
        lg[tid] = a.relb[rel_bucket(qpos - s) * NH + h]; }
    __syncthreads();
    const int l16 = lane & 15, kq = lane >> 4;
    const f32x4 q0 = *(const f32x4*)(a.QS + (size_t)q * AW + h * HD + 8 * l16), q1 = *(const f32x4*)(a.QS + (size_t)q * AW + h * HD + 8 * l16 + 4);
#pragma unroll
    for (int i = 0; i < 8; ++i) { const int k = 32 * wid + 4 * i + kq; const int ro = rowoff[k];
        const float* kr = ro >= 0 ? a.ck + ((size_t)ro * NH + h) * HD : a.knew + ((size_t)(b * DT + (-ro - 1))) * AW + h * HD;
        const f32x4 k0 = *(const f32x4*)(kr + 8 * l16), k1 = *(const f32x4*)(kr + 8 * l16 + 4);
        float d = (q0[0] * k0[0] + q0[1] * k0[1]) + (q0[2] * k0[2] + q0[3] * k0[3]) + (q1[0] * k1[0] + q1[1] * k1[1]) + (q1[2] * k1[2] + q1[3] * k1[3]);
        d += __shfl_xor(d, 1); d += __shfl_xor(d, 2); d += __shfl_xor(d, 4); d += __shfl_xor(d, 8);
        if (l16 == 0) lg[k] = lg[k] + d * 0.08838834764831845f; }
    __syncthreads();
    float mx = fmaxf(fmaxf(lg[lane], lg[lane + 64]), fmaxf(lg[lane + 128], lg[lane + 192]));
#pragma unroll
    for (int o = 1; o < 64; o <<= 1) mx = fmaxf(mx, __shfl_xor(mx, o));
    const float e0 = __expf(lg[lane] - mx), e1 = __expf(lg[lane + 64] - mx), e2 = __expf(lg[lane + 128] - mx), e3 = __expf(lg[lane + 192] - mx);
    const float ssum = wave_sum((e0 + e1) + (e2 + e3));
    __syncthreads();
    if (wid == 0) { lg[lane] = e0; lg[lane + 64] = e1; lg[lane + 128] = e2; lg[lane + 192] = e3; }
    __syncthreads();
    const int g = tid >> 7, d = tid & 127; float o = 0.f;
#pragma unroll 8
    for (int k = 64 * g; k < 64 * g + 64; ++k) { const int ro = rowoff[k];
        const float* vr = ro >= 0 ? a.cv + ((size_t)ro * NH + h) * HD : a.vnew + ((size_t)(b * DT + (-ro - 1))) * AW + h * HD;
        o = fmaf(lg[k], vr[d], o); }
    part[g * 128 + d] = o;
    __syncthreads();
    if (tid < 128) { const float r = ((part[tid] + part[128 + tid]) + (part[256 + tid] + part[384 + tid])) / ssum;
        a.ATT[(size_t)(MPR + q) * AW + h * HD + tid] = (bf16)(cvt_pk_bf16(r, 0.f) & 0xffffu); }
    __syncthreads();
    (void)red;
}

__device__ __forceinline__ void final_norm(Frame& F, float* out, const float* SSQ2, const float* gf) {
    const int gw = F.vcu * NWAVES + F.wave, NGW = F.G * NWAVES;
    for (int m = gw; m < MTOT; m += NGW) {
        float* row = m < MPR ? out + OUT_Y + (size_t)m * D : out + OUT_YS + (size_t)(m - MPR) * D;
        const float rs = 1.0f / sqrtf(__hip_atomic_load(SSQ2 + m, RLX_AGENT) * (1.0f / D) + EPS);
        GAS f32x4* xr = (GAS f32x4*)row + F.lane; const GAS f32x4* gr = (const GAS f32x4*)gf + F.lane;
#pragma unroll
        for (int j = 0; j < 8; ++j) { const f32x4 v = xr[64 * j], gg = gr[64 * j]; xr[64 * j] = v * rs * gg; }
    }
}

struct Args { const void* in[18]; float* out; unsigned char* ws; int ph_lo, ph_hi; };

template <int PH_LO, int PH_HI>
__global__ void __launch_bounds__(NWAVES * 64, 2) fwd(Args args) {
    extern __shared__ __attribute__((aligned(16))) unsigned char lds[];
    Frame F;
    F.lds = (LAS unsigned char*)lds;
    F.MISC = (volatile LAS unsigned*)(F.lds + MISC_OFF);
    F.tid = threadIdx.x; F.lane = F.tid & 63; F.wave = __builtin_amdgcn_readfirstlane(F.tid >> 6);
    F.G = gridDim.x; { const int bx = blockIdx.x; F.vcu = (F.G % 8 == 0) ? (bx % 8) * (F.G / 8) + bx / 8 : bx; }
    F.ctl = (gu32*)(args.ws + WS_CTL);
#define x_prompt ((const float*)args.in[0])
#define x_sample ((const float*)args.in[1])
#define cache_k ((const float*)args.in[2])
#define cache_v ((const float*)args.in[3])
#define cache_kidx ((const float*)args.in[4])
#define state_conv ((const float*)args.in[5])
#define page_table ((const int*)args.in[6])
#define rel_bias ((const float*)args.in[7])
#define norm_mix_g ((const float*)args.in[8])
#define w_in ((const float*)args.in[9])
#define conv_w ((const float*)args.in[10])
#define w_pa ((const float*)args.in[11])
#define w_pb ((const float*)args.in[12])
#define w_o ((const float*)args.in[13])
#define norm_mlp_g ((const float*)args.in[14])
#define w_mlp_in ((const float*)args.in[15])
#define w_mlp_out ((const float*)args.in[16])
#define norm_final_g ((const float*)args.in[17])
#define out (args.out)
#define WinT ((bf16*)(args.ws + WS_WINT))
#define WpaT ((bf16*)(args.ws + WS_WPAT))
#define WpbT ((bf16*)(args.ws + WS_WPBT))
#define WoT ((bf16*)(args.ws + WS_WOT))
#define W1T ((bf16*)(args.ws + WS_W1T))
#define W2T ((bf16*)(args.ws + WS_W2T))
#define HBUF ((bf16*)(args.ws + WS_H))
#define QH ((bf16*)(args.ws + WS_QH))
#define KH ((bf16*)(args.ws + WS_KH))
#define VH ((bf16*)(args.ws + WS_VH))
#define QI ((bf16*)(args.ws + WS_QI))
#define KIB ((bf16*)(args.ws + WS_KIB))
#define WI ((float*)(args.ws + WS_WI))
#define CXB ((bf16*)(args.ws + WS_CXB))
#define SGA ((bf16*)(args.ws + WS_SGA))
#define SGB ((bf16*)(args.ws + WS_SGB))
#define MASKW ((u64*)(args.ws + WS_MASK))
#define ATT ((bf16*)(args.ws + WS_ATT))
#define CBY ((bf16*)(args.ws + WS_CBY))
#define MX ((bf16*)(args.ws + WS_MX))
#define X2 ((float*)(args.ws + WS_X2))
#define XB ((bf16*)(args.ws + WS_XB))
#define HID ((bf16*)(args.ws + WS_HID))
#define QS ((float*)(args.ws + WS_QS))
#define SSC ((float*)(args.ws + WS_SSC))
#define SEL ((int*)(args.ws + WS_SEL))
#define SSQ1 ((float*)(args.ws + WS_CTL) + CW_SSQ1)
#define SSQ2 ((float*)(args.ws + WS_CTL) + CW_SSQ2)

    for (int u = F.tid; u < (LDS_BYTES - LDSCTL_OFF) / 4; u += NWAVES * 64) ((LAS unsigned*)(F.lds + LDSCTL_OFF))[u] = 0u;
    __syncthreads();
    XcdBarrier bar; bar.bar = (unsigned*)(F.ctl + CW_BAR); bar.x = 0; bar.st = nullptr;
    if (N_LAUNCHES == 1) bar = xcd_barrier_post((unsigned*)(F.ctl + CW_BAR), F.MISC + 8);
#define GRID_BAR() do { if (N_LAUNCHES == 1) xcd_barrier(bar); } while (0)
    constexpr int lo = PH_LO, hi = PH_HI;
#ifndef PHASE_MASK
#define PHASE_MASK 0x3ff
#endif
#define IN(k) (((PHASE_MASK >> (k)) & 1) && lo <= (k) && (k) < hi)
#define BOTH(k) (IN(k) && IN((k) + 1))

    if (IN(0)) { asm volatile("; PHASE_MARK 0" ::: "memory");
        P0Args a{x_prompt, x_sample, norm_mix_g, w_in, w_pa, w_pb, w_o, norm_mlp_g, w_mlp_in, w_mlp_out, WinT, WpaT, WpbT, WoT, W1T, W2T, HBUF};
        p0_prologue(F, a);
        if (BOTH(0)) GRID_BAR();
    }
    if (IN(1)) { asm volatile("; PHASE_MARK 1" ::: "memory");
        pg8::Gemm g{HBUF, WinT, HBUF, WinT, D}; pg8::StaticOrder S; S.init(MPAD, NINP, F.G, (int)blockIdx.x);
        EpiInProj E{out, QH, KH, VH, QI, KIB, CXB, SGA, SGB, WI, QS};
        pg8::gemm_phase<EpiInProj, pg8::StaticOrder, PG8_ALIGN, PG8_SP2>(F.lds + RING_OFF, g, S, E);
        if (BOTH(1)) GRID_BAR();
    }
    if (IN(2)) { asm volatile("; PHASE_MARK 2" ::: "memory");
        for (int L = F.vcu; L < 256; L += F.G) {
            idx_unit(F.lds, QI, KIB, WI, MASKW, L >> 7, L & 127, F.tid, F.wave, F.lane);
            const int L2 = 511 - L;
            idx_unit(F.lds, QI, KIB, WI, MASKW, L2 >> 7, L2 & 127, F.tid, F.wave, F.lane);
        }
        for (int L = F.vcu; L < 256; L += F.G) sidx_unit(QI, KIB, WI, cache_kidx, page_table, SSC, L >> 5, L & 31, F.wave, F.lane);
        ConvArgs ca{CXB, conv_w, state_conv, CBY, out};
        conv_items(F, ca);
        if (BOTH(2)) GRID_BAR();
    }
    if (IN(3)) { asm volatile("; PHASE_MARK 3" ::: "memory");
        typedef att::BlockRef<bf16, bf16> BR;
        auto mkref = [&](int L) { const int bh = L >> 3, qb = L & 7, b = bh >> 3, h = bh & 7; BR r;
            r.Q = QH + ((size_t)bh * T + (size_t)qb * 256) * HD; r.K = KH + (size_t)bh * T * HD; r.V = VH + (size_t)bh * T * HD;
            r.O = ATT + ((size_t)b * T + (size_t)qb * 256) * AW + h * HD; r.P0 = qb * 256; r.MW = MASKW + ((size_t)b * T + (size_t)qb * 256) * 32; return r; };
        auto mkstrip = [&](int L) { const int h = (L >> 3) & 7; const float c31 = rel_bias[31 * NH + h];
            for (int i = F.tid; i < att::STRIP_N; i += NWAVES * 64) { const int dist = i - 256;
                ((LAS float*)(F.lds + att::STRIP_OFF))[i] = (dist >= 0 && dist < 113) ? (rel_bias[rel_bucket(dist) * NH + h] - c31) * (1.0f / att::SCALE) : 0.f; } };
        if (F.vcu < 256) {
            int L = F.vcu; BR cur = mkref(L);
            att::Seam<bf16> S;
            mkstrip(L);
            att::causal_swa_prime<bf16, bf16>(cur, 1 << 30, (char*)lds, S);
            for (;;) {
                const bool last = L + F.G >= 256;
                const BR nxt = last ? cur : mkref(L + F.G);
                att::causal_swa_block<bf16, bf16>(cur, nxt, T, 1 << 30, (char*)lds, F.lds, S);
                if (last) break;
                cur = nxt; L += F.G;
                mkstrip(L); __syncthreads();
            }
        }
        VM_WAIT(); __syncthreads();
        if (F.G == 256) { if ((F.vcu & 7) == 0) ssel_unit(F.lds, SSC, SEL, F.vcu >> 3, F.tid, F.wave, F.lane); }
        else for (int q = F.vcu; q < MS; q += F.G) ssel_unit(F.lds, SSC, SEL, q, F.tid, F.wave, F.lane);
        if (BOTH(3)) GRID_BAR();
    }
    if (IN(4)) { asm volatile("; PHASE_MARK 4" ::: "memory");
        SAttArgs sa{QS, out + OUT_KS, out + OUT_VS, cache_k, cache_v, rel_bias, page_table, SEL, ATT};
        for (int L = F.vcu; L < MS * NH; L += F.G) satt_unit(F.lds, sa, L >> 3, L & 7, F.tid, F.wave, F.lane);
        if (BOTH(4)) GRID_BAR();
    }
    if (IN(5)) { asm volatile("; PHASE_MARK 5" ::: "memory");
        pg8::Gemm g{ATT, WpaT, CBY, WpbT, AW}; pg8::StaticOrder S; S.init(MPAD, D, F.G, (int)blockIdx.x, 2);
        EpiMix E{SGA, SGB, MX};
        pg8::gemm_phase<EpiMix, pg8::StaticOrder, PG8_ALIGN, PG8_SP2>(F.lds + RING_OFF, g, S, E);
        if (BOTH(5)) GRID_BAR();
    }
    if (IN(6)) { asm volatile("; PHASE_MARK 6" ::: "memory");
        pg8::Gemm g{MX, WoT, MX, WoT, D}; pg8::StaticOrder S; S.init(MPAD, D, F.G, (int)blockIdx.x);
        EpiWo E{x_prompt, x_sample, X2, XB, SSQ1};
        pg8::gemm_phase<EpiWo, pg8::StaticOrder, PG8_ALIGN, PG8_SP2>(F.lds + RING_OFF, g, S, E);
        if (BOTH(6)) GRID_BAR();
    }
    if (IN(7)) { asm volatile("; PHASE_MARK 7" ::: "memory");
        pg8::Gemm g{XB, W1T, XB, W1T, D}; pg8::StaticOrder S; S.init(MPAD, FF, F.G, (int)blockIdx.x);
        EpiUp E{SSQ1, HID};
        pg8::gemm_phase<EpiUp, pg8::StaticOrder, PG8_ALIGN, PG8_SP2>(F.lds + RING_OFF, g, S, E);
        if (BOTH(7)) GRID_BAR();
    }
    if (IN(8)) { asm volatile("; PHASE_MARK 8" ::: "memory");
        pg8::Gemm g{HID, W2T, HID, W2T, FF}; pg8::StaticOrder S; S.init(MPAD, D, F.G, (int)blockIdx.x);
        EpiDown E{X2, out, SSQ2};
        pg8::gemm_phase<EpiDown, pg8::StaticOrder, PG8_ALIGN, PG8_SP2>(F.lds + RING_OFF, g, S, E);
        if (BOTH(8)) GRID_BAR();
    }
    if (IN(9)) asm volatile("; PHASE_MARK 9" ::: "memory");
    if (IN(9)) final_norm(F, out, SSQ2, norm_final_g);
#undef IN
#undef BOTH
#undef GRID_BAR
}
#undef x_prompt
#undef x_sample
#undef cache_k
#undef cache_v
#undef cache_kidx
#undef state_conv
#undef page_table
#undef rel_bias
#undef norm_mix_g
#undef w_in
#undef conv_w
#undef w_pa
#undef w_pb
#undef w_o
#undef norm_mlp_g
#undef w_mlp_in
#undef w_mlp_out
#undef norm_final_g
#undef out
#undef WinT
#undef WpaT
#undef WpbT
#undef WoT
#undef W1T
#undef W2T
#undef HBUF
#undef QH
#undef KH
#undef VH
#undef QI
#undef KIB
#undef WI
#undef CXB
#undef SGA
#undef SGB
#undef MASKW
#undef ATT
#undef CBY
#undef MX
#undef X2
#undef XB
#undef HID
#undef QS
#undef SSC
#undef SEL
#undef SSQ1
#undef SSQ2

template <int PH_LO, int PH_HI> static bool launch_range(int grid, const Args& a, hipStream_t stream) {
    static bool attr = false;
    if (!attr) { if (hipFuncSetAttribute((const void*)fwd<PH_LO, PH_HI>, hipFuncAttributeMaxDynamicSharedMemorySize, LDS_BYTES) != hipSuccess) { fprintf(stderr, "kernel_launch: hipFuncSetAttribute failed\n"); return false; } attr = true; }
    hipLaunchKernelGGL((fwd<PH_LO, PH_HI>), dim3(grid), dim3(NWAVES * 64), LDS_BYTES, stream, a);
    const hipError_t le = hipPeekAtLastError();
    if (le != hipSuccess) { fprintf(stderr, "kernel_launch: launch of phases [%d,%d) failed: %s\n", PH_LO, PH_HI, hipGetErrorName(le)); return false; }
    return true;
}
extern "C" void kernel_launch(void* const* d_in, const int* in_sizes, int n_in, void* d_out, int out_size, void* d_ws, size_t ws_size, hipStream_t stream) {
    static int grid = 0;
    if (grid == 0) {
        if (n_in != 18 || ws_size < WS_END) { fprintf(stderr, "kernel_launch: built for 18 inputs and >= %zu bytes of workspace; got n_in %d, ws %zu; nothing launched\n", (size_t)WS_END, n_in, ws_size); grid = -1; return; }
        int dev = 0, cus = 0;
        if (hipGetDevice(&dev) != hipSuccess || hipDeviceGetAttribute(&cus, hipDeviceAttributeMultiprocessorCount, dev) != hipSuccess) { grid = -1; return; }
        grid = cus;
    }
    if (grid < 0) return;
    (void)in_sizes; (void)out_size;
    if (hipMemsetAsync((char*)d_ws + WS_CTL, 0, CTL_ZERO_BYTES, stream) != hipSuccess) { fprintf(stderr, "kernel_launch: hipMemsetAsync failed\n"); return; }
    Args a{};
    for (int i = 0; i < 18; ++i) a.in[i] = d_in[i];
    a.out = (float*)d_out; a.ws = (unsigned char*)d_ws;
    if constexpr (N_LAUNCHES == 1) { launch_range<0, NPH>(grid, a, stream); }
    else {
        if (!launch_range<0, 1>(grid, a, stream)) return;
        if (!launch_range<1, 2>(grid, a, stream)) return;
        if (!launch_range<2, 3>(grid, a, stream)) return;
        if (!launch_range<3, 4>(grid, a, stream)) return;
        if (!launch_range<4, 5>(grid, a, stream)) return;
        if (!launch_range<5, 6>(grid, a, stream)) return;
        if (!launch_range<6, 7>(grid, a, stream)) return;
        if (!launch_range<7, 8>(grid, a, stream)) return;
        if (!launch_range<8, 9>(grid, a, stream)) return;
        launch_range<9, 10>(grid, a, stream);
    }
}
```

Measured before the change: 1.623 ms.

## Switch to single persistent launch with grid barriers and rework per-phase register handling

Sets the default launch count from ten to one, so all phases run inside one persistent kernel separated by cross-XCD grid barriers instead of separate launches. Thread ids are recomputed per phase from mbcnt, and kernel arguments are read through the kernarg segment pointer, apparently to cut register pressure across the fused kernel. The indexer top-k ballots are grouped to skip empty word groups, and sched barriers are added in the sparse selection. The attention phase no longer pipelines across blocks, which gives up cross-unit prefetch. The single launch depends on every workgroup being co-resident for the spin barriers.

```diff
diff --git a/kernel.hip b/kernel.hip
--- a/kernel.hip
+++ b/kernel.hip
@@ -3,7 +3,7 @@
 #include <cstdint>
 
 #ifndef MK_N_LAUNCHES
-#define MK_N_LAUNCHES 10
+#define MK_N_LAUNCHES 1
 #endif
 
 constexpr int T = 2048, NB = 4, MPR = NB * T;
@@ -72,8 +72,9 @@
     __device__ __forceinline__ void done(const Unit&) const {}
 };
 template <class Epi, class Sched, bool ALIGN_EPI = false, bool SP2 = false>
-__device__ __forceinline__ void gemm_phase(PG8_LAS unsigned char* lds, const Gemm g, const Sched& S, const Epi& E) {
-    const int tid = threadIdx.x, wid = __builtin_amdgcn_readfirstlane(tid >> 6), lane = tid & 63, wr = wid >> 2, wc = wid & 3, fr = lane & 15, fq = lane >> 4;
+__device__ __forceinline__ void gemm_phase(PG8_LAS unsigned char* lds, const Gemm g, const Sched& S, const Epi& E, int tid_in) {
+    int tid_ = tid_in; asm volatile("" : "+v"(tid_));
+    const int tid = tid_, wid = __builtin_amdgcn_readfirstlane(tid >> 6), lane = tid & 63, wr = wid >> 2, wc = wid & 3, fr = lane & 15, fq = lane >> 4;
     const int K = g.K, nt = K / BK;
     unsigned voffA[2], voffB[2];
 #pragma unroll
@@ -347,10 +348,11 @@
 struct XcdBarrier {
     unsigned* bar; unsigned x;
     volatile LAS unsigned* st;
+    int w0;
 };
 
 __device__ __forceinline__ XcdBarrier xcd_barrier_post(unsigned* bar, volatile LAS unsigned* st) {
-    XcdBarrier b; b.bar = bar; b.x = xb_xcc_id(); b.st = st;
+    XcdBarrier b; b.bar = bar; b.x = xb_xcc_id(); b.st = st; b.w0 = __builtin_amdgcn_readfirstlane(threadIdx.x >> 6);
     if (threadIdx.x == 0) (void)xb_add(&bar[XB_XCNT(b.x)], 1u);
     return b;
 }
@@ -371,7 +373,7 @@
 __device__ __forceinline__ void xcd_barrier(const XcdBarrier& b) {
     asm volatile("s_waitcnt vmcnt(0)" ::: "memory");
     __syncthreads();
-    if (threadIdx.x == 0) {
+    if (b.w0 == 0 && __builtin_amdgcn_mbcnt_hi(~0u, __builtin_amdgcn_mbcnt_lo(~0u, 0u)) == 0u) {
         unsigned* bar = b.bar;
         __builtin_amdgcn_s_waitcnt(0);
         unsigned nloc = b.st[0], nx = b.st[1];
@@ -526,9 +528,9 @@
 #define SWRITE_KF(bf) do { *(bf16x8*)(K_lds + (bf) * SHM_K + kws) = pack8(S.sf0, S.sf1); *(bf16x8*)(K_lds + (bf) * SHM_K + kws + 32 * 256) = pack8(S.sf2, S.sf3); } while (0)
 #define SWRITE_VF(bf) do { *(bf16x8*)(V_lds + (bf) * SHM_V + vst0) = pack8(S.sf0, S.sf1); *(bf16x8*)(V_lds + (bf) * SHM_V + vst1) = pack8(S.sf2, S.sf3); } while (0)
 template <class TIn, class TOut>
-__device__ __forceinline__ void causal_swa_prime(const BlockRef<TIn, TOut>& cur, int W, char* lds, Seam<TIn>& S) {
+__device__ __forceinline__ void causal_swa_prime(const BlockRef<TIn, TOut>& cur, int W, char* lds, Seam<TIn>& S, int tid_in) {
     constexpr bool F32 = same_t<TIn, float>::v;
-    const int tid = threadIdx.x, wid = __builtin_amdgcn_readfirstlane(tid >> 6), lane = tid & 63, r32 = lane & 31, hi = lane >> 5;
+    const int tid = tid_in, wid = __builtin_amdgcn_readfirstlane(tid >> 6), lane = tid & 63, r32 = lane & 31, hi = lane >> 5;
     const int sr = tid >> 4, sc = (tid & 15) * 8, kws = KSWZ(sr, sc * 2); char* K_lds = lds + 2 * SHM_V;
     const int kb0 = swa_jlo(cur.P0, W) * KVBLK;
     for (int d0 = 0; d0 < 8; ++d0) S.qr[d0] = load8<TIn>(cur.Q + (size_t)(wid * QBLK + r32) * D + d0 * 16 + hi * 8);
@@ -537,9 +539,9 @@
     __syncthreads();
 }
 template <class TIn, class TOut>
-__device__ __forceinline__ void causal_swa_block(const BlockRef<TIn, TOut>& cur, const BlockRef<TIn, TOut>& nxt, int skv, int W, char* lds, __attribute__((address_space(3))) unsigned char* lds_base3, Seam<TIn>& S) {
+__device__ __forceinline__ void causal_swa_block(const BlockRef<TIn, TOut>& cur, const BlockRef<TIn, TOut>& nxt, int skv, int W, char* lds, __attribute__((address_space(3))) unsigned char* lds_base3, Seam<TIn>& S, int tid_in) {
     constexpr bool F32 = same_t<TIn, float>::v;
-    const int tid = threadIdx.x, wid = __builtin_amdgcn_readfirstlane(tid >> 6), lane = tid & 63, r32 = lane & 31, hi = lane >> 5;
+    const int tid = tid_in, wid = __builtin_amdgcn_readfirstlane(tid >> 6), lane = tid & 63, r32 = lane & 31, hi = lane >> 5;
     const int j_lo = swa_jlo(cur.P0, W);
     int j_hi = (cur.P0 + QB - 1) / KVBLK + 1; if (j_hi > skv / KVBLK) j_hi = skv / KVBLK;
     const int NT = j_hi - j_lo;
@@ -813,13 +815,16 @@
             for (int jt = 0; jt < 8; ++jt) skey[8 * c + jt] = 0u;
         }
     }
+    const int ng = (ntw + 7) >> 3;
     unsigned prefix = 0u;
     if (t0 + 1 >= TOPK) {
         for (int bit = 31; bit >= 0; --bit) {
             const unsigned cand = prefix | (1u << bit);
             int cA = 0, cB = 0;
 #pragma unroll
-            for (int j = 0; j < 64; ++j) if (j < ntw) { const u64 mm = __ballot(skey[j] >= cand); cA += __popc((unsigned)mm); cB += __popc((unsigned)(mm >> 32)); }
+            for (int g = 0; g < 8; ++g) if (g < ng) {
+#pragma unroll
+                for (int jj = 0; jj < 8; ++jj) { const u64 mm = __ballot(skey[8 * g + jj] >= cand); cA += __popc((unsigned)mm); cB += __popc((unsigned)(mm >> 32)); } }
             const int cnt = hf ? cB : cA;
             if (cnt >= TOPK) prefix = cand;
         }
@@ -827,13 +832,18 @@
     const unsigned theta = (tme < TOPK) ? 1u : prefix;
     u64* mwA = MASKW + (size_t)(b * T + t0) * 32; u64* mwB = mwA + 32;
 #pragma unroll
-    for (int j2 = 0; j2 < 32; ++j2) {
-        u64 m0 = 0, m1 = 0;
-        if (2 * j2 < ntw) m0 = __ballot(skey[2 * j2] >= theta);
-        if (2 * j2 + 1 < ntw) m1 = __ballot(skey[2 * j2 + 1] >= theta);
-        const u64 wA = (m0 & 0xffffffffull) | (m1 << 32), wB = (m0 >> 32) | (m1 & 0xffffffff00000000ull);
-        if (lane == 0) mwA[j2] = wA;
-        if (lane == 32) mwB[j2] = wB;
+    for (int g = 0; g < 8; ++g) {
+        if (g < ng) {
+#pragma unroll
+            for (int jj = 0; jj < 4; ++jj) { const int j2 = 4 * g + jj;
+                const u64 m0 = __ballot(skey[2 * j2] >= theta), m1 = __ballot(skey[2 * j2 + 1] >= theta);
+                const u64 wA = (m0 & 0xffffffffull) | (m1 << 32), wB = (m0 >> 32) | (m1 & 0xffffffff00000000ull);
+                if (lane == 0) mwA[j2] = wA;
+                if (lane == 32) mwB[j2] = wB; }
+        } else {
+            if (lane < 4) mwA[4 * g + lane] = 0ull;
+            if (lane >= 32 && lane < 36) mwB[4 * g + lane - 32] = 0ull;
+        }
     }
 }
 
@@ -926,6 +936,7 @@
 
 __device__ __forceinline__ void ssel_unit(LAS unsigned char* lds, const float* SSC, int* SEL, int q, int tid, int wid, int lane) {
     LAS int* cw = (LAS int*)lds;
+    asm volatile("" : "+v"(tid));
     const int tq = q & (DT - 1);
     unsigned v[33];
 #pragma unroll
@@ -937,7 +948,7 @@
         const unsigned cand = prefix | (1u << bit);
         int c = 0;
 #pragma unroll
-        for (int i = 0; i < 33; ++i) c += __popcll(__ballot(v[i] >= cand));
+        for (int i = 0; i < 33; ++i) { c += __popcll(__ballot(v[i] >= cand)); if ((i & 7) == 7) __builtin_amdgcn_sched_barrier(0); }
         const int par = bit & 1;
         if (lane == 0) cw[par * 8 + wid] = c;
         __syncthreads();
@@ -949,7 +960,7 @@
     const unsigned theta = prefix;
     int mycnt = 0;
 #pragma unroll
-    for (int i = 0; i < 33; ++i) mycnt += __popcll(__ballot(v[i] >= theta));
+    for (int i = 0; i < 33; ++i) { mycnt += __popcll(__ballot(v[i] >= theta)); if ((i & 7) == 7) __builtin_amdgcn_sched_barrier(0); }
     __syncthreads();
     if (lane == 0) cw[64 + wid] = mycnt;
     __syncthreads();
@@ -960,7 +971,7 @@
 #pragma unroll
     for (int i = 0; i < 33; ++i) { const u64 mm = __ballot(v[i] >= theta);
         if (v[i] >= theta) { const int pos = base + __popcll(mm & ltmask); if (pos < TOPK) SEL[q * TOPK + pos] = tid + 512 * i; }
-        base += __popcll(mm); }
+        base += __popcll(mm); if ((i & 3) == 3) __builtin_amdgcn_sched_barrier(0); }
     __syncthreads();
 }
 
@@ -1026,60 +1037,63 @@
     Frame F;
     F.lds = (LAS unsigned char*)lds;
     F.MISC = (volatile LAS unsigned*)(F.lds + MISC_OFF);
-    F.tid = threadIdx.x; F.lane = F.tid & 63; F.wave = __builtin_amdgcn_readfirstlane(F.tid >> 6);
+    const int wave0 = __builtin_amdgcn_readfirstlane(threadIdx.x >> 6);
+    F.tid = threadIdx.x; F.lane = F.tid & 63; F.wave = wave0;
     F.G = gridDim.x; { const int bx = blockIdx.x; F.vcu = (F.G % 8 == 0) ? (bx % 8) * (F.G / 8) + bx / 8 : bx; }
-    F.ctl = (gu32*)(args.ws + WS_CTL);
-#define x_prompt ((const float*)args.in[0])
-#define x_sample ((const float*)args.in[1])
-#define cache_k ((const float*)args.in[2])
-#define cache_v ((const float*)args.in[3])
-#define cache_kidx ((const float*)args.in[4])
-#define state_conv ((const float*)args.in[5])
-#define page_table ((const int*)args.in[6])
-#define rel_bias ((const float*)args.in[7])
-#define norm_mix_g ((const float*)args.in[8])
-#define w_in ((const float*)args.in[9])
-#define conv_w ((const float*)args.in[10])
-#define w_pa ((const float*)args.in[11])
-#define w_pb ((const float*)args.in[12])
-#define w_o ((const float*)args.in[13])
-#define norm_mlp_g ((const float*)args.in[14])
-#define w_mlp_in ((const float*)args.in[15])
-#define w_mlp_out ((const float*)args.in[16])
-#define norm_final_g ((const float*)args.in[17])
-#define out (args.out)
-#define WinT ((bf16*)(args.ws + WS_WINT))
-#define WpaT ((bf16*)(args.ws + WS_WPAT))
-#define WpbT ((bf16*)(args.ws + WS_WPBT))
-#define WoT ((bf16*)(args.ws + WS_WOT))
-#define W1T ((bf16*)(args.ws + WS_W1T))
-#define W2T ((bf16*)(args.ws + WS_W2T))
-#define HBUF ((bf16*)(args.ws + WS_H))
-#define QH ((bf16*)(args.ws + WS_QH))
-#define KH ((bf16*)(args.ws + WS_KH))
-#define VH ((bf16*)(args.ws + WS_VH))
-#define QI ((bf16*)(args.ws + WS_QI))
-#define KIB ((bf16*)(args.ws + WS_KIB))
-#define WI ((float*)(args.ws + WS_WI))
-#define CXB ((bf16*)(args.ws + WS_CXB))
-#define SGA ((bf16*)(args.ws + WS_SGA))
-#define SGB ((bf16*)(args.ws + WS_SGB))
-#define MASKW ((u64*)(args.ws + WS_MASK))
-#define ATT ((bf16*)(args.ws + WS_ATT))
-#define CBY ((bf16*)(args.ws + WS_CBY))
-#define MX ((bf16*)(args.ws + WS_MX))
-#define X2 ((float*)(args.ws + WS_X2))
-#define XB ((bf16*)(args.ws + WS_XB))
-#define HID ((bf16*)(args.ws + WS_HID))
-#define QS ((float*)(args.ws + WS_QS))
-#define SSC ((float*)(args.ws + WS_SSC))
-#define SEL ((int*)(args.ws + WS_SEL))
-#define SSQ1 ((float*)(args.ws + WS_CTL) + CW_SSQ1)
-#define SSQ2 ((float*)(args.ws + WS_CTL) + CW_SSQ2)
+    typedef const __attribute__((address_space(4))) Args* ArgsP;
+    ArgsP AP = (ArgsP)__builtin_amdgcn_kernarg_segment_ptr();
+    F.ctl = (gu32*)(AP->ws + WS_CTL);
+#define x_prompt ((const float*)AP->in[0])
+#define x_sample ((const float*)AP->in[1])
+#define cache_k ((const float*)AP->in[2])
+#define cache_v ((const float*)AP->in[3])
+#define cache_kidx ((const float*)AP->in[4])
+#define state_conv ((const float*)AP->in[5])
+#define page_table ((const int*)AP->in[6])
+#define rel_bias ((const float*)AP->in[7])
+#define norm_mix_g ((const float*)AP->in[8])
+#define w_in ((const float*)AP->in[9])
+#define conv_w ((const float*)AP->in[10])
+#define w_pa ((const float*)AP->in[11])
+#define w_pb ((const float*)AP->in[12])
+#define w_o ((const float*)AP->in[13])
+#define norm_mlp_g ((const float*)AP->in[14])
+#define w_mlp_in ((const float*)AP->in[15])
+#define w_mlp_out ((const float*)AP->in[16])
+#define norm_final_g ((const float*)AP->in[17])
+#define out (AP->out)
+#define WinT ((bf16*)(AP->ws + WS_WINT))
+#define WpaT ((bf16*)(AP->ws + WS_WPAT))
+#define WpbT ((bf16*)(AP->ws + WS_WPBT))
+#define WoT ((bf16*)(AP->ws + WS_WOT))
+#define W1T ((bf16*)(AP->ws + WS_W1T))
+#define W2T ((bf16*)(AP->ws + WS_W2T))
+#define HBUF ((bf16*)(AP->ws + WS_H))
+#define QH ((bf16*)(AP->ws + WS_QH))
+#define KH ((bf16*)(AP->ws + WS_KH))
+#define VH ((bf16*)(AP->ws + WS_VH))
+#define QI ((bf16*)(AP->ws + WS_QI))
+#define KIB ((bf16*)(AP->ws + WS_KIB))
+#define WI ((float*)(AP->ws + WS_WI))
+#define CXB ((bf16*)(AP->ws + WS_CXB))
+#define SGA ((bf16*)(AP->ws + WS_SGA))
+#define SGB ((bf16*)(AP->ws + WS_SGB))
+#define MASKW ((u64*)(AP->ws + WS_MASK))
+#define ATT ((bf16*)(AP->ws + WS_ATT))
+#define CBY ((bf16*)(AP->ws + WS_CBY))
+#define MX ((bf16*)(AP->ws + WS_MX))
+#define X2 ((float*)(AP->ws + WS_X2))
+#define XB ((bf16*)(AP->ws + WS_XB))
+#define HID ((bf16*)(AP->ws + WS_HID))
+#define QS ((float*)(AP->ws + WS_QS))
+#define SSC ((float*)(AP->ws + WS_SSC))
+#define SEL ((int*)(AP->ws + WS_SEL))
+#define SSQ1 ((float*)(AP->ws + WS_CTL) + CW_SSQ1)
+#define SSQ2 ((float*)(AP->ws + WS_CTL) + CW_SSQ2)
 
     for (int u = F.tid; u < (LDS_BYTES - LDSCTL_OFF) / 4; u += NWAVES * 64) ((LAS unsigned*)(F.lds + LDSCTL_OFF))[u] = 0u;
     __syncthreads();
-    XcdBarrier bar; bar.bar = (unsigned*)(F.ctl + CW_BAR); bar.x = 0; bar.st = nullptr;
+    XcdBarrier bar; bar.bar = (unsigned*)(F.ctl + CW_BAR); bar.x = 0; bar.st = nullptr; bar.w0 = wave0;
     if (N_LAUNCHES == 1) bar = xcd_barrier_post((unsigned*)(F.ctl + CW_BAR), F.MISC + 8);
 #define GRID_BAR() do { if (N_LAUNCHES == 1) xcd_barrier(bar); } while (0)
     constexpr int lo = PH_LO, hi = PH_HI;
@@ -1089,18 +1103,18 @@
 #define IN(k) (((PHASE_MASK >> (k)) & 1) && lo <= (k) && (k) < hi)
 #define BOTH(k) (IN(k) && IN((k) + 1))
 
-    if (IN(0)) { asm volatile("; PHASE_MARK 0" ::: "memory");
+    if (IN(0)) { F.tid = wave0 * 64 + (int)__builtin_amdgcn_mbcnt_hi(~0u, __builtin_amdgcn_mbcnt_lo(~0u, 0u)); asm volatile("" : "+v"(F.tid)); asm volatile("" : "+s"(AP)); F.lane = F.tid & 63; F.wave = __builtin_amdgcn_readfirstlane(F.tid >> 6); asm volatile("; PHASE_MARK 0" ::: "memory");
         P0Args a{x_prompt, x_sample, norm_mix_g, w_in, w_pa, w_pb, w_o, norm_mlp_g, w_mlp_in, w_mlp_out, WinT, WpaT, WpbT, WoT, W1T, W2T, HBUF};
         p0_prologue(F, a);
         if (BOTH(0)) GRID_BAR();
     }
-    if (IN(1)) { asm volatile("; PHASE_MARK 1" ::: "memory");
+    if (IN(1)) { F.tid = wave0 * 64 + (int)__builtin_amdgcn_mbcnt_hi(~0u, __builtin_amdgcn_mbcnt_lo(~0u, 0u)); asm volatile("" : "+v"(F.tid)); asm volatile("" : "+s"(AP)); F.lane = F.tid & 63; F.wave = __builtin_amdgcn_readfirstlane(F.tid >> 6); asm volatile("; PHASE_MARK 1" ::: "memory");
         pg8::Gemm g{HBUF, WinT, HBUF, WinT, D}; pg8::StaticOrder S; S.init(MPAD, NINP, F.G, (int)blockIdx.x);
         EpiInProj E{out, QH, KH, VH, QI, KIB, CXB, SGA, SGB, WI, QS};
-        pg8::gemm_phase<EpiInProj, pg8::StaticOrder, PG8_ALIGN, PG8_SP2>(F.lds + RING_OFF, g, S, E);
+        pg8::gemm_phase<EpiInProj, pg8::StaticOrder, PG8_ALIGN, PG8_SP2>(F.lds + RING_OFF, g, S, E, F.tid);
         if (BOTH(1)) GRID_BAR();
     }
-    if (IN(2)) { asm volatile("; PHASE_MARK 2" ::: "memory");
+    if (IN(2)) { F.tid = wave0 * 64 + (int)__builtin_amdgcn_mbcnt_hi(~0u, __builtin_amdgcn_mbcnt_lo(~0u, 0u)); asm volatile("" : "+v"(F.tid)); asm volatile("" : "+s"(AP)); F.lane = F.tid & 63; F.wave = __builtin_amdgcn_readfirstlane(F.tid >> 6); asm volatile("; PHASE_MARK 2" ::: "memory");
         for (int L = F.vcu; L < 256; L += F.G) {
             idx_unit(F.lds, QI, KIB, WI, MASKW, L >> 7, L & 127, F.tid, F.wave, F.lane);
             const int L2 = 511 - L;
@@ -1111,7 +1125,7 @@
         conv_items(F, ca);
         if (BOTH(2)) GRID_BAR();
     }
-    if (IN(3)) { asm volatile("; PHASE_MARK 3" ::: "memory");
+    if (IN(3)) { F.tid = wave0 * 64 + (int)__builtin_amdgcn_mbcnt_hi(~0u, __builtin_amdgcn_mbcnt_lo(~0u, 0u)); asm volatile("" : "+v"(F.tid)); asm volatile("" : "+s"(AP)); F.lane = F.tid & 63; F.wave = __builtin_amdgcn_readfirstlane(F.tid >> 6); asm volatile("; PHASE_MARK 3" ::: "memory");
         typedef att::BlockRef<bf16, bf16> BR;
         auto mkref = [&](int L) { const int bh = L >> 3, qb = L & 7, b = bh >> 3, h = bh & 7; BR r;
             r.Q = QH + ((size_t)bh * T + (size_t)qb * 256) * HD; r.K = KH + (size_t)bh * T * HD; r.V = VH + (size_t)bh * T * HD;
@@ -1119,55 +1133,48 @@
         auto mkstrip = [&](int L) { const int h = (L >> 3) & 7; const float c31 = rel_bias[31 * NH + h];
             for (int i = F.tid; i < att::STRIP_N; i += NWAVES * 64) { const int dist = i - 256;
                 ((LAS float*)(F.lds + att::STRIP_OFF))[i] = (dist >= 0 && dist < 113) ? (rel_bias[rel_bucket(dist) * NH + h] - c31) * (1.0f / att::SCALE) : 0.f; } };
-        if (F.vcu < 256) {
-            int L = F.vcu; BR cur = mkref(L);
+        for (int L = F.vcu; L < 256; L += F.G) {
+            const BR cur = mkref(L);
             att::Seam<bf16> S;
             mkstrip(L);
-            att::causal_swa_prime<bf16, bf16>(cur, 1 << 30, (char*)lds, S);
-            for (;;) {
-                const bool last = L + F.G >= 256;
-                const BR nxt = last ? cur : mkref(L + F.G);
-                att::causal_swa_block<bf16, bf16>(cur, nxt, T, 1 << 30, (char*)lds, F.lds, S);
-                if (last) break;
-                cur = nxt; L += F.G;
-                mkstrip(L); __syncthreads();
-            }
+            att::causal_swa_prime<bf16, bf16>(cur, 1 << 30, (char*)lds, S, F.tid);
+            att::causal_swa_block<bf16, bf16>(cur, cur, T, 1 << 30, (char*)lds, F.lds, S, F.tid);
+            VM_WAIT(); __syncthreads();
         }
         VM_WAIT(); __syncthreads();
-        if (F.G == 256) { if ((F.vcu & 7) == 0) ssel_unit(F.lds, SSC, SEL, F.vcu >> 3, F.tid, F.wave, F.lane); }
-        else for (int q = F.vcu; q < MS; q += F.G) ssel_unit(F.lds, SSC, SEL, q, F.tid, F.wave, F.lane);
+        for (int u = F.vcu; u < 8 * MS; u += F.G) if ((u & 7) == 0) ssel_unit(F.lds, SSC, SEL, u >> 3, F.tid, F.wave, F.lane);
         if (BOTH(3)) GRID_BAR();
     }
-    if (IN(4)) { asm volatile("; PHASE_MARK 4" ::: "memory");
+    if (IN(4)) { F.tid = wave0 * 64 + (int)__builtin_amdgcn_mbcnt_hi(~0u, __builtin_amdgcn_mbcnt_lo(~0u, 0u)); asm volatile("" : "+v"(F.tid)); asm volatile("" : "+s"(AP)); F.lane = F.tid & 63; F.wave = __builtin_amdgcn_readfirstlane(F.tid >> 6); asm volatile("; PHASE_MARK 4" ::: "memory");
         SAttArgs sa{QS, out + OUT_KS, out + OUT_VS, cache_k, cache_v, rel_bias, page_table, SEL, ATT};
         for (int L = F.vcu; L < MS * NH; L += F.G) satt_unit(F.lds, sa, L >> 3, L & 7, F.tid, F.wave, F.lane);
         if (BOTH(4)) GRID_BAR();
     }
-    if (IN(5)) { asm volatile("; PHASE_MARK 5" ::: "memory");
+    if (IN(5)) { F.tid = wave0 * 64 + (int)__builtin_amdgcn_mbcnt_hi(~0u, __builtin_amdgcn_mbcnt_lo(~0u, 0u)); asm volatile("" : "+v"(F.tid)); asm volatile("" : "+s"(AP)); F.lane = F.tid & 63; F.wave = __builtin_amdgcn_readfirstlane(F.tid >> 6); asm volatile("; PHASE_MARK 5" ::: "memory");
         pg8::Gemm g{ATT, WpaT, CBY, WpbT, AW}; pg8::StaticOrder S; S.init(MPAD, D, F.G, (int)blockIdx.x, 2);
         EpiMix E{SGA, SGB, MX};
-        pg8::gemm_phase<EpiMix, pg8::StaticOrder, PG8_ALIGN, PG8_SP2>(F.lds + RING_OFF, g, S, E);
+        pg8::gemm_phase<EpiMix, pg8::StaticOrder, PG8_ALIGN, PG8_SP2>(F.lds + RING_OFF, g, S, E, F.tid);
         if (BOTH(5)) GRID_BAR();
     }
-    if (IN(6)) { asm volatile("; PHASE_MARK 6" ::: "memory");
+    if (IN(6)) { F.tid = wave0 * 64 + (int)__builtin_amdgcn_mbcnt_hi(~0u, __builtin_amdgcn_mbcnt_lo(~0u, 0u)); asm volatile("" : "+v"(F.tid)); asm volatile("" : "+s"(AP)); F.lane = F.tid & 63; F.wave = __builtin_amdgcn_readfirstlane(F.tid >> 6); asm volatile("; PHASE_MARK 6" ::: "memory");
         pg8::Gemm g{MX, WoT, MX, WoT, D}; pg8::StaticOrder S; S.init(MPAD, D, F.G, (int)blockIdx.x);
         EpiWo E{x_prompt, x_sample, X2, XB, SSQ1};
-        pg8::gemm_phase<EpiWo, pg8::StaticOrder, PG8_ALIGN, PG8_SP2>(F.lds + RING_OFF, g, S, E);
+        pg8::gemm_phase<EpiWo, pg8::StaticOrder, PG8_ALIGN, PG8_SP2>(F.lds + RING_OFF, g, S, E, F.tid);
         if (BOTH(6)) GRID_BAR();
     }
-    if (IN(7)) { asm volatile("; PHASE_MARK 7" ::: "memory");
+    if (IN(7)) { F.tid = wave0 * 64 + (int)__builtin_amdgcn_mbcnt_hi(~0u, __builtin_amdgcn_mbcnt_lo(~0u, 0u)); asm volatile("" : "+v"(F.tid)); asm volatile("" : "+s"(AP)); F.lane = F.tid & 63; F.wave = __builtin_amdgcn_readfirstlane(F.tid >> 6); asm volatile("; PHASE_MARK 7" ::: "memory");
         pg8::Gemm g{XB, W1T, XB, W1T, D}; pg8::StaticOrder S; S.init(MPAD, FF, F.G, (int)blockIdx.x);
         EpiUp E{SSQ1, HID};
-        pg8::gemm_phase<EpiUp, pg8::StaticOrder, PG8_ALIGN, PG8_SP2>(F.lds + RING_OFF, g, S, E);
+        pg8::gemm_phase<EpiUp, pg8::StaticOrder, PG8_ALIGN, PG8_SP2>(F.lds + RING_OFF, g, S, E, F.tid);
         if (BOTH(7)) GRID_BAR();
     }
-    if (IN(8)) { asm volatile("; PHASE_MARK 8" ::: "memory");
+    if (IN(8)) { F.tid = wave0 * 64 + (int)__builtin_amdgcn_mbcnt_hi(~0u, __builtin_amdgcn_mbcnt_lo(~0u, 0u)); asm volatile("" : "+v"(F.tid)); asm volatile("" : "+s"(AP)); F.lane = F.tid & 63; F.wave = __builtin_amdgcn_readfirstlane(F.tid >> 6); asm volatile("; PHASE_MARK 8" ::: "memory");
         pg8::Gemm g{HID, W2T, HID, W2T, FF}; pg8::StaticOrder S; S.init(MPAD, D, F.G, (int)blockIdx.x);
         EpiDown E{X2, out, SSQ2};
-        pg8::gemm_phase<EpiDown, pg8::StaticOrder, PG8_ALIGN, PG8_SP2>(F.lds + RING_OFF, g, S, E);
+        pg8::gemm_phase<EpiDown, pg8::StaticOrder, PG8_ALIGN, PG8_SP2>(F.lds + RING_OFF, g, S, E, F.tid);
         if (BOTH(8)) GRID_BAR();
     }
-    if (IN(9)) asm volatile("; PHASE_MARK 9" ::: "memory");
+    if (IN(9)) F.tid = wave0 * 64 + (int)__builtin_amdgcn_mbcnt_hi(~0u, __builtin_amdgcn_mbcnt_lo(~0u, 0u)); asm volatile("" : "+v"(F.tid)); asm volatile("" : "+s"(AP)); F.lane = F.tid & 63; F.wave = __builtin_amdgcn_readfirstlane(F.tid >> 6); asm volatile("; PHASE_MARK 9" ::: "memory");
     if (IN(9)) final_norm(F, out, SSQ2, norm_final_g);
 #undef IN
 #undef BOTH
```

New measurement: 1.621 ms. No clear change (-0.1%).
